# Kernel optimization log

Measured on AMD Instinct MI355X. Metric: run time of the kernel, lower is better.

The kernel has to match this reference:

```python
"""Four-layer hybrid bidirectional encoder trunk.

Inputs:  x (BATCH, SEQ, D_MODEL) float32, mem (BATCH, 256, D_MODEL) float32, plus weights.
Output:  (BATCH, SEQ, D_MODEL) float32.

Even layers: one pre-RMSNorm sub-layer whose single combined input projection feeds three
parallel head groups: (A) windowed grouped-query softmax attention (+-128 tokens, ALiBi,
per-head sink logit, banded 128-blocks), (B) bidirectional HGRN2 gated linear recurrence with
state expansion and layer-growing forget lower bound (chunkwise), (M) 4-head cross-attention
into the memory tokens. Odd layers: (C) bidirectional GLA with low-rank gate (chunkwise) and (M).
Every group output is multiplied by a SiLU gate path of its own width (Mamba-style widening),
the groups are concatenated and mapped back by one output projection, then added to the
residual stream. A final RMSNorm closes the trunk.
"""
import jax, jax.numpy as jnp
from jax import lax
import numpy as np

D_MODEL = 1024
BATCH = 4
SEQ = 4096
DEPTH = 4

N_Q_A = 8
N_KV_A = 2
HEAD_DIM_A = 64
W_A = N_Q_A * HEAD_DIM_A
W_KV_A = N_KV_A * HEAD_DIM_A
WINDOW = 128
BLOCK = 128
N_HEADS_B = 4
HEAD_DIM_B = 128
W_B = N_HEADS_B * HEAD_DIM_B
N_HEADS_C = 4
DK_C = 128
DV_C = 256
WK_C = N_HEADS_C * DK_C
WV_C = N_HEADS_C * DV_C
GATE_RANK = 16
GATE_TEMP = 16.0
N_MEM = 256
N_HEADS_M = 4
HEAD_DIM_M = 128
W_M = N_HEADS_M * HEAD_DIM_M

CHUNK = 16
EPS = 1e-6
MASK_VALUE = -1e30
MIN_GATE = 1e-30
N_EVEN = (DEPTH + 1) // 2
N_ODD = DEPTH // 2
EVEN_SIZES = (W_A, W_KV_A, W_KV_A, W_A, W_B, W_B, W_B, W_B, W_B, W_M, W_M)
ODD_SIZES = (WK_C, WK_C, WV_C, WV_C, GATE_RANK, GATE_RANK, W_M, W_M)
EVEN_IN = sum(EVEN_SIZES)
ODD_IN = sum(ODD_SIZES)
MIX_EVEN = W_A + W_B + W_M
MIX_ODD = WV_C + W_M


def rmsnorm(x, g):
    xf = x.astype(jnp.float32)
    y = xf * lax.rsqrt(jnp.mean(xf * xf, axis=-1, keepdims=True) + EPS)
    return (y * g.astype(jnp.float32)).astype(x.dtype)


def split_cols(t, sizes):
    return jnp.split(t, [int(s) for s in np.cumsum(sizes)[:-1]], axis=-1)


def split_heads(t, n_heads):
    B, T, W = t.shape
    return t.reshape(B, T, n_heads, W // n_heads).transpose(0, 2, 1, 3)


def merge_heads(t):
    B, H, T, d = t.shape
    return t.transpose(0, 2, 1, 3).reshape(B, T, H * d)


def group_rmsnorm(o, g, n_heads):
    B, T, W = o.shape
    y = rmsnorm(o.reshape(B, T, n_heads, W // n_heads), g.reshape(n_heads, W // n_heads))
    return y.reshape(B, T, W)


def alibi_slopes(n):
    return 2.0 ** (-8.0 * jnp.arange(1, n + 1, dtype=jnp.float32) / n)


def window_attention(q, k, v, sink):
    """q (B,Hq,T,d), k/v (B,Hkv,T,d), sink (Hq,). Each query sees keys with |t-s| <= WINDOW."""
    f32 = jnp.float32
    B, Hq, T, d = q.shape
    Hkv = k.shape[1]
    G = Hq // Hkv
    nb = T // BLOCK

    def key_blocks(t):
        tp = jnp.pad(t.astype(f32), ((0, 0), (0, 0), (BLOCK, BLOCK), (0, 0)))
        tp = tp.reshape(B, Hkv, nb + 2, BLOCK, d)
        return jnp.concatenate([tp[:, :, :-2], tp[:, :, 1:-1], tp[:, :, 2:]], axis=3)

    kb, vb = key_blocks(k), key_blocks(v)
    qb = q.astype(f32).reshape(B, Hkv, G, nb, BLOCK, d)
    s = jnp.einsum('bngcid,bncjd->bngcij', qb, kb) * (d ** -0.5)
    i = jnp.arange(BLOCK)[:, None]
    j = jnp.arange(3 * BLOCK)[None, :]
    dist = jnp.abs(i - j + BLOCK).astype(f32)
    kpos = (jnp.arange(nb)[:, None, None] - 1) * BLOCK + j[None]
    valid = (dist <= WINDOW)[None] & (kpos >= 0) & (kpos < T)
    slopes = alibi_slopes(Hq).reshape(Hkv, G, 1, 1, 1)
    s = jnp.where(valid, s - slopes * dist, MASK_VALUE)
    sk = sink.astype(f32).reshape(Hkv, G, 1, 1, 1)
    m = jnp.maximum(jnp.max(s, axis=-1, keepdims=True), sk)
    p = jnp.where(valid, jnp.exp(s - m), 0.0)
    denom = jnp.sum(p, axis=-1, keepdims=True) + jnp.exp(sk - m)
    o = jnp.einsum('bngcij,bncjd->bngcid', p, vb) / denom
    return o.reshape(B, Hq, T, d)


def chunked_gated_scan(q, k, v, log_f):
    """S_t = diag(f_t) S_{t-1} + k_t^T v_t ; o_t = q_t S_t, evaluated chunk by chunk.
    q,k,log_f (B,H,T,dk); v (B,H,T,dv) -> (B,H,T,dv) float32."""
    f32 = jnp.float32
    B, H, T, dk = q.shape
    dv = v.shape[-1]
    n = T // CHUNK

    def to_chunks(t):
        return t.astype(f32).reshape(B, H, n, CHUNK, t.shape[-1]).transpose(2, 0, 1, 3, 4)

    qc, kc, vc, gc = to_chunks(q), to_chunks(k), to_chunks(v), to_chunks(log_f)
    lower = jnp.tril(jnp.ones((CHUNK, CHUNK), dtype=bool))[:, :, None]

    def step(S, inp):
        qi, ki, vi, gi = inp
        b = jnp.cumsum(gi, axis=-2)
        b_last = b[:, :, -1:, :]
        o_inter = jnp.einsum('bhtk,bhkv->bhtv', qi * jnp.exp(b), S)
        diff = b[:, :, :, None, :] - b[:, :, None, :, :]
        decay = jnp.where(lower, jnp.exp(jnp.where(lower, diff, 0.0)), 0.0)
        A = jnp.einsum('bhtk,bhtsk,bhsk->bhts', qi, decay, ki)
        o_intra = jnp.einsum('bhts,bhsv->bhtv', A, vi)
        S_new = jnp.exp(b_last)[:, :, 0, :, None] * S + jnp.einsum(
            'bhsk,bhsv->bhkv', ki * jnp.exp(b_last - b), vi)
        return S_new, o_inter + o_intra

    S0 = jnp.zeros((B, H, dk, dv), f32)
    _, oc = lax.scan(step, S0, (qc, kc, vc, gc))
    return oc.transpose(1, 2, 0, 3, 4).reshape(B, H, T, dv)


def bidir_scan(q, k_fwd, k_bwd, v, lf_fwd, lf_bwd):
    """Sum of a left-to-right and a right-to-left scan with separate decays / input gates."""
    flip = lambda t: jnp.flip(t, axis=2)
    fwd = chunked_gated_scan(q, k_fwd, v, lf_fwd)
    bwd = flip(chunked_gated_scan(flip(q), flip(k_bwd), flip(v), flip(lf_bwd)))
    return fwd + bwd


def hgrn_forget(z, lb):
    """f = lb + (1-lb) sigmoid(z); returns (log f, 1 - f) in float32."""
    zf = z.astype(jnp.float32)
    f = lb + (1.0 - lb) * jax.nn.sigmoid(zf)
    log_f = jnp.log(jnp.maximum(f, MIN_GATE))
    k = (1.0 - lb) * jax.nn.sigmoid(-zf)
    return log_f, k


def memory_attention(q, mem_n, w_kv):
    """q (B,T,W_M), mem_n (B,N_MEM,D) -> (B,T,W_M); position-free cross-attention."""
    f32 = jnp.float32
    k, v = jnp.split(mem_n @ w_kv, 2, axis=-1)
    qh = split_heads(q, N_HEADS_M).astype(f32)
    kh = split_heads(k, N_HEADS_M).astype(f32)
    vh = split_heads(v, N_HEADS_M).astype(f32)
    p = jax.nn.softmax(jnp.einsum('bhtd,bhsd->bhts', qh, kh) * (HEAD_DIM_M ** -0.5), axis=-1)
    return merge_heads(jnp.einsum('bhts,bhsd->bhtd', p, vh)).astype(q.dtype)


def even_layer(x, g_norm, w_in, sink, lb, hgrn_g, w_out, mem_n, w_kv):
    h = rmsnorm(x, g_norm)
    qA, kA, vA, gA, qB, zBf, zBb, iB, gB, qM, gM = split_cols(h @ w_in, EVEN_SIZES)
    a = window_attention(split_heads(qA, N_Q_A), split_heads(kA, N_KV_A),
                         split_heads(vA, N_KV_A), sink)
    a = merge_heads(a).astype(x.dtype) * jax.nn.silu(gA)
    lf_f, k_f = hgrn_forget(zBf, lb[0])
    lf_b, k_b = hgrn_forget(zBb, lb[1])
    sh = lambda t: split_heads(t, N_HEADS_B)
    o = bidir_scan(sh(jax.nn.silu(qB)), sh(k_f), sh(k_b), sh(iB), sh(lf_f), sh(lf_b))
    o = group_rmsnorm(merge_heads(o).astype(x.dtype), hgrn_g, N_HEADS_B) * jax.nn.silu(gB)
    mo = memory_attention(qM, mem_n, w_kv) * jax.nn.silu(gM)
    return jnp.concatenate([a, o, mo], axis=-1) @ w_out


def odd_layer(x, g_norm, w_in, w_up, b_gate, gla_g, w_out, mem_n, w_kv):
    h = rmsnorm(x, g_norm)
    qC, kC, vC, gC, rf, rb, qM, gM = split_cols(h @ w_in, ODD_SIZES)
    lf_f = jax.nn.log_sigmoid((rf @ w_up[0] + b_gate[0]).astype(jnp.float32)) / GATE_TEMP
    lf_b = jax.nn.log_sigmoid((rb @ w_up[1] + b_gate[1]).astype(jnp.float32)) / GATE_TEMP
    sh = lambda t: split_heads(t, N_HEADS_C)
    kh = sh(kC)
    o = bidir_scan(sh(qC * (DK_C ** -0.5)), kh, kh, sh(vC), sh(lf_f), sh(lf_b))
    o = group_rmsnorm(merge_heads(o).astype(x.dtype), gla_g, N_HEADS_C) * jax.nn.silu(gC)
    mo = memory_attention(qM, mem_n, w_kv) * jax.nn.silu(gM)
    return jnp.concatenate([o, mo], axis=-1) @ w_out


def setup_inputs(seed: int = 0) -> dict:
    key = jax.random.key(seed)
    ks = jax.random.split(key, 18)
    nrm = lambda k, shape, scale: jax.random.normal(k, shape, jnp.float32) * scale
    return {
        "x": nrm(ks[0], (BATCH, SEQ, D_MODEL), 1.0),
        "mem": nrm(ks[1], (BATCH, N_MEM, D_MODEL), 1.0),
        "norm_even": 1.0 + nrm(ks[2], (N_EVEN, D_MODEL), 0.02),
        "w_in_even": nrm(ks[3], (N_EVEN, D_MODEL, EVEN_IN), D_MODEL ** -0.5),
        "sink": nrm(ks[4], (N_EVEN, N_Q_A), 0.5),
        "lb_param": nrm(ks[5], (N_EVEN, 2, W_B), 0.5),
        "hgrn_norm": 1.0 + nrm(ks[6], (N_EVEN, W_B), 0.02),
        "w_out_even": nrm(ks[7], (N_EVEN, MIX_EVEN, D_MODEL), MIX_EVEN ** -0.5),
        "norm_odd": 1.0 + nrm(ks[8], (N_ODD, D_MODEL), 0.02),
        "w_in_odd": nrm(ks[9], (N_ODD, D_MODEL, ODD_IN), D_MODEL ** -0.5),
        "w_gate_up": nrm(ks[10], (N_ODD, 2, GATE_RANK, WK_C), GATE_RANK ** -0.5),
        "b_gate": nrm(ks[11], (N_ODD, 2, WK_C), 0.1),
        "gla_norm": 1.0 + nrm(ks[12], (N_ODD, WV_C), 0.02),
        "w_out_odd": nrm(ks[13], (N_ODD, MIX_ODD, D_MODEL), MIX_ODD ** -0.5),
        "mem_norm": 1.0 + nrm(ks[14], (D_MODEL,), 0.02),
        "w_mem_kv": nrm(ks[15], (DEPTH, D_MODEL, 2 * W_M), D_MODEL ** -0.5),
        "final_norm": 1.0 + nrm(ks[16], (D_MODEL,), 0.02),
    }


def reference(x, mem, norm_even, w_in_even, sink, lb_param, hgrn_norm, w_out_even,
              norm_odd, w_in_odd, w_gate_up, b_gate, gla_norm, w_out_odd,
              mem_norm, w_mem_kv, final_norm):
    mem_n = rmsnorm(mem, mem_norm)
    lbs = jax.nn.softmax(lb_param.astype(jnp.float32), axis=0)
    lower = jnp.cumsum(lbs, axis=0) - lbs[0]
    for l in range(DEPTH):
        i = l // 2
        if l % 2 == 0:
            x = x + even_layer(x, norm_even[i], w_in_even[i], sink[i], lower[i],
                               hgrn_norm[i], w_out_even[i], mem_n, w_mem_kv[l])
        else:
            x = x + odd_layer(x, norm_odd[i], w_in_odd[i], w_gate_up[i], b_gate[i],
                              gla_norm[i], w_out_odd[i], mem_n, w_mem_kv[l])
    return rmsnorm(x, final_norm)
```

## Files before the change

### kernel.hip

```cpp
#include <hip/hip_runtime.h>
#include <cstdio>
#include <cstdint>

#ifndef TEST_MASK
#define TEST_MASK 0xFFFF
#endif
#ifndef USE_MFMA_ATTN
#define USE_MFMA_ATTN 1
#endif
#ifndef USE_MFMA_SCAN
#define USE_MFMA_SCAN 1
#endif
#ifndef USE_PG8
#define USE_PG8 1
#endif
#ifndef MK_ONE_LAUNCH
#define MK_ONE_LAUNCH 1
#endif

#define GAS __attribute__((address_space(1)))
#define LAS __attribute__((address_space(3)))
typedef unsigned short bf16;
typedef unsigned v4u __attribute__((ext_vector_type(4)));
typedef unsigned v2u __attribute__((ext_vector_type(2)));
typedef float f32x4 __attribute__((ext_vector_type(4)));
typedef GAS unsigned gu32;
#define RLX_AGENT __ATOMIC_RELAXED, __HIP_MEMORY_SCOPE_AGENT
#define LDS_WAIT() asm volatile("s_waitcnt lgkmcnt(0)" ::: "memory")
#define VM_WAIT() asm volatile("s_waitcnt vmcnt(0)" ::: "memory")

constexpr int NWAVES = 8, NTHR = 512;
constexpr int BATCH = 4, T = 4096, D = 1024, M = BATCH * T, DEPTH = 4;
constexpr int NMEM = 256;
constexpr int NP_E = 3328, NP_O = 2816, NMIX = 1536, NIN_E = 4864, NIN_O = 4352, NIN_O_SRC = 4128;
constexpr int E_QA = 0, E_KA = 512, E_VA = 640, E_QB = 768, E_ZF = 1280, E_ZB = 1792, E_IB = 2304, E_QM = 2816;
constexpr int O_QC = 0, O_KC = 512, O_VC = 1024, O_QM = 2048, O_RF = 2560, O_RB = 2576;
constexpr int X_GA = 0, X_GB = 512, X_GM = 1024, X_GC = 0;
constexpr float EPS = 1e-6f;

constexpr size_t MiB = 1u << 20;
constexpr size_t WS_CTL = 0, CTL_ZERO_BYTES = 1 * MiB;
constexpr size_t WS_WIN = 2 * MiB;
constexpr size_t WS_WOUT = 12 * MiB;
constexpr size_t WS_WKV = 24 * MiB;
constexpr size_t WS_MEMK = 32 * MiB;
constexpr size_t WS_MEMVT = 36 * MiB;
constexpr size_t WS_MEMN = 40 * MiB;
constexpr size_t WS_MIX = 43 * MiB;
constexpr size_t WS_P = 91 * MiB;
constexpr size_t WS_HN = 195 * MiB;
constexpr size_t WS_OE = 195 * MiB;
constexpr size_t WS_OO = 192 * MiB;
constexpr size_t WS_L_E = 195 * MiB, WS_OG_E = 227 * MiB;
constexpr size_t WS_L_O = 179 * MiB, WS_OG_O = 211 * MiB;
constexpr size_t WS_LOGD = 243 * MiB;
constexpr size_t WS_END = 256 * MiB;

constexpr int CW_BAR = 4096;

__device__ __forceinline__ float bf2f(bf16 v) { return __uint_as_float(((unsigned)v) << 16); }
__device__ __forceinline__ unsigned f2bf(float f) { unsigned u = __float_as_uint(f); return (u + 0x7fffu + ((u >> 16) & 1u)) >> 16; }
__device__ __forceinline__ unsigned pk2(float lo, float hi) { return f2bf(lo) | (f2bf(hi) << 16); }
__device__ __forceinline__ float wave_sum(float v) {
#pragma unroll
    for (int o = 1; o < 64; o <<= 1) v += __shfl_xor(v, o);
    return v;
}
__device__ __forceinline__ float wave_max(float v) {
#pragma unroll
    for (int o = 1; o < 64; o <<= 1) v = fmaxf(v, __shfl_xor(v, o));
    return v;
}
__device__ __forceinline__ float sigmoidf_(float z) { return 1.f / (1.f + __expf(-z)); }
__device__ __forceinline__ float siluf_(float z) { return z / (1.f + __expf(-z)); }

#define XB_TMO      128
#define XB_XCNT(j)  (256  + 64 * (j))
#define XB_XSUB(j)  (1280 + 64 * (j))
#define XB_XGEN(j)  (2304 + 64 * (j))
#define XB_TOP      3328
#define XB_TOPGEN   3392
#define XCD_BAR_WORDS 3456
#define XB_SPIN_CAP (1u << 22)
__device__ __forceinline__ unsigned xb_ld(unsigned* p)              { return __hip_atomic_load(p, __ATOMIC_RELAXED, __HIP_MEMORY_SCOPE_AGENT); }
__device__ __forceinline__ unsigned xb_add(unsigned* p, unsigned v) { return __hip_atomic_fetch_add(p, v, __ATOMIC_RELAXED, __HIP_MEMORY_SCOPE_AGENT); }
__device__ __forceinline__ unsigned xb_xcc_id() { return (unsigned)__builtin_amdgcn_s_getreg((3 << 11) | 20) & 0xFu; }
#define XB_SPIN(cond, bar) do { unsigned _sp = 0; while (cond) { __builtin_amdgcn_s_sleep(1); \
    if ((++_sp & 255u) == 0u) { if (xb_ld(&(bar)[XB_TMO])) break; if (_sp > XB_SPIN_CAP) { atomicAdd(&(bar)[XB_TMO], 1u); break; } } } } while (0)
struct XcdBarrier { unsigned* bar; unsigned x; volatile LAS unsigned* st; };
__device__ __forceinline__ XcdBarrier xcd_barrier_post(unsigned* bar, volatile LAS unsigned* st) {
    XcdBarrier b; b.bar = bar; b.x = xb_xcc_id(); b.st = st;
    if (threadIdx.x == 0) (void)xb_add(&bar[XB_XCNT(b.x)], 1u);
    return b;
}
__device__ __forceinline__ void xcd_barrier_complete(unsigned* bar, unsigned x, unsigned& nloc, unsigned& nx) {
    const unsigned G = gridDim.x * gridDim.y * gridDim.z;
    unsigned sum, cnt, mine, sp = 0u;
    for (;;) {
        sum = 0u; cnt = 0u; mine = 0u;
#pragma unroll
        for (unsigned j = 0; j < 16; ++j) { const unsigned c = xb_ld(&bar[XB_XCNT(j)]); sum += c; cnt += (c > 0u) ? 1u : 0u; mine = (j == x) ? c : mine; }
        if (sum == G) break;
        __builtin_amdgcn_s_sleep(1);
        if ((++sp & 255u) == 0u) { if (xb_ld(&bar[XB_TMO])) break; if (sp > XB_SPIN_CAP) { atomicAdd(&bar[XB_TMO], 1u); break; } }
    }
    nloc = mine > 0u ? mine : 1u; nx = cnt > 0u ? cnt : 1u;
}
__device__ __forceinline__ void xcd_barrier(const XcdBarrier& b) {
    asm volatile("s_waitcnt vmcnt(0)" ::: "memory");
    __syncthreads();
    if (threadIdx.x == 0) {
        unsigned* bar = b.bar; unsigned bx = b.x; asm volatile("" : "+s"(bar), "+s"(bx));
        __builtin_amdgcn_s_waitcnt(0);
        unsigned nloc = b.st[0], nx = b.st[1];
        if (nloc == 0u) { xcd_barrier_complete(bar, bx, nloc, nx); b.st[0] = nloc; b.st[1] = nx; }
        const unsigned old = xb_add(&bar[XB_XSUB(bx)], 1u);
        const unsigned gen = old / nloc;
        if (old + 1u == (gen + 1u) * nloc) {
            __builtin_amdgcn_fence(__ATOMIC_RELEASE, "agent");
            asm volatile("s_waitcnt vmcnt(0)" ::: "memory");
            const unsigned og = xb_add(&bar[XB_TOP], 1u);
            const unsigned tg = og / nx;
            if (og + 1u == (tg + 1u) * nx) xb_add(&bar[XB_TOPGEN], 1u);
            else XB_SPIN(xb_ld(&bar[XB_TOPGEN]) == tg, bar);
            __builtin_amdgcn_fence(__ATOMIC_ACQUIRE, "agent");
            xb_add(&bar[XB_XGEN(bx)], 1u);
            asm volatile("s_waitcnt vmcnt(0)" ::: "memory");
        } else {
            XB_SPIN(xb_ld(&bar[XB_XGEN(bx)]) == gen, bar);
            __builtin_amdgcn_fence(__ATOMIC_ACQUIRE, "agent");
            asm volatile("s_waitcnt vmcnt(0)" ::: "memory");
        }
    }
    __syncthreads();
}

constexpr int RING_BYTES = 139264;
constexpr int MISC_OFF = RING_BYTES + 320;
constexpr int LDS_BYTES = 147456;

struct Args { const float* in[17]; float* out; unsigned char* ws; int ph_lo, ph_hi; };
static_assert(sizeof(Args) == 17 * 8 + 8 + 8 + 8, "Args has no padding");

struct Ctx {
    LAS unsigned char* lds;
    int tid, lane, wave, G, bid;
    float* out; unsigned char* ws;
};

__device__ __forceinline__ void transpose_item(const float* W, int K, int N, bf16* WT, int k0, int n0, int drow0, LAS float* scr, int lane) {
    asm volatile("" : "+v"(lane));
#pragma unroll 8
    for (int i = 0; i < 32; ++i) { const int kk = 2 * i + (lane >> 5); scr[kk * 33 + (lane & 31)] = W[(size_t)(k0 + kk) * N + n0 + (lane & 31)]; }
    LDS_WAIT(); asm volatile("" ::: "memory");
    const int c = lane & 7;
#pragma unroll
    for (int j = 0; j < 4; ++j) { const int n = (lane >> 3) + 8 * j; const LAS float* s = scr + (8 * c) * 33 + n;
        v4u o; o.x = pk2(s[0 * 33], s[1 * 33]); o.y = pk2(s[2 * 33], s[3 * 33]); o.z = pk2(s[4 * 33], s[5 * 33]); o.w = pk2(s[6 * 33], s[7 * 33]);
        *(GAS v4u*)(WT + (size_t)(drow0 + n) * K + k0 + 8 * c) = o; }
    LDS_WAIT(); asm volatile("" ::: "memory");
}
__device__ __forceinline__ int map_even(int n0) {
    if (n0 < 768) return n0;
    if (n0 < 1280) return NP_E + X_GA + (n0 - 768);
    if (n0 < 3328) return E_QB + (n0 - 1280);
    if (n0 < 3840) return NP_E + X_GB + (n0 - 3328);
    if (n0 < 4352) return E_QM + (n0 - 3840);
    return NP_E + X_GM + (n0 - 4352);
}
__device__ __forceinline__ int map_odd(int n0) {
    if (n0 < 2048) return n0;
    if (n0 < 3072) return NP_O + X_GC + (n0 - 2048);
    if (n0 < 3104) return O_RF + (n0 - 3072);
    if (n0 < 3616) return O_QM + (n0 - 3104);
    return NP_O + X_GM + (n0 - 3616);
}
__device__ __forceinline__ int win_items(int l) { return (l & 1) ? (16 * (NIN_O_SRC / 32) + 224) : (16 * (NIN_E / 32)); }
__device__ __forceinline__ void win_item(const Ctx& C, const float* w_even, const float* w_odd, int l, int it, LAS float* scr) {
    bf16* WT = (bf16*)(C.ws + WS_WIN);
    if (l & 1) {
        const int nconv = 16 * (NIN_O_SRC / 32);
        if (it < nconv) { const int nb = it % (NIN_O_SRC / 32), kb = it / (NIN_O_SRC / 32);
            transpose_item(w_odd + (size_t)(l >> 1) * D * NIN_O_SRC, D, NIN_O_SRC, WT, kb * 64, nb * 32, map_odd(nb * 32), scr, C.lane); }
        else { const int r = 2592 + (it - nconv);
            GAS v4u* p = (GAS v4u*)(WT + (size_t)r * D); v4u z = {0u, 0u, 0u, 0u}; p[C.lane] = z; p[C.lane + 64] = z; }
    } else {
        const int nb = it % (NIN_E / 32), kb = it / (NIN_E / 32);
        transpose_item(w_even + (size_t)(l >> 1) * D * NIN_E, D, NIN_E, WT, kb * 64, nb * 32, map_even(nb * 32), scr, C.lane);
    }
}
__device__ __forceinline__ void rms_row_to_bf16(const float* xrow, const float* g, bf16* orow, int lane) {
    asm volatile("" : "+v"(lane));
    const GAS f32x4* xr = (const GAS f32x4*)xrow + lane; const GAS f32x4* gr = (const GAS f32x4*)g + lane;
    f32x4 v[4]; float s = 0.f;
#pragma unroll
    for (int j = 0; j < 4; ++j) { v[j] = xr[64 * j]; s += (v[j].x * v[j].x + v[j].y * v[j].y) + (v[j].z * v[j].z + v[j].w * v[j].w); }
    const float rstd = 1.f / sqrtf(wave_sum(s) * (1.f / D) + EPS);
    GAS unsigned long long* o8 = (GAS unsigned long long*)orow + lane;
#pragma unroll
    for (int j = 0; j < 4; ++j) { const f32x4 gg = gr[64 * j];
        o8[64 * j] = (unsigned long long)pk2(v[j].x * rstd * gg.x, v[j].y * rstd * gg.y) | ((unsigned long long)pk2(v[j].z * rstd * gg.z, v[j].w * rstd * gg.w) << 32); }
}
__device__ __forceinline__ void rms_row_to_f32(const float* xrow, const float* g, float* orow, int lane) {
    asm volatile("" : "+v"(lane));
    const GAS f32x4* xr = (const GAS f32x4*)xrow + lane; const GAS f32x4* gr = (const GAS f32x4*)g + lane;
    f32x4 v[4]; float s = 0.f;
#pragma unroll
    for (int j = 0; j < 4; ++j) { v[j] = xr[64 * j]; s += (v[j].x * v[j].x + v[j].y * v[j].y) + (v[j].z * v[j].z + v[j].w * v[j].w); }
    const float rstd = 1.f / sqrtf(wave_sum(s) * (1.f / D) + EPS);
    GAS f32x4* o = (GAS f32x4*)orow + lane;
#pragma unroll
    for (int j = 0; j < 4; ++j) { const f32x4 gg = gr[64 * j]; o[64 * j] = v[j] * rstd * gg; }
}

__device__ __forceinline__ void phase_prep(const Ctx& C, const Args& A) {
    LAS float* scr = (LAS float*)(C.lds + C.wave * 16384);
    const int gw = C.bid * NWAVES + C.wave, NGW = C.G * NWAVES;
    constexpr int I_OUT = (1536 / 64) * (1024 / 32), I_KV = (1024 / 64) * (1024 / 32);
    const int I_IN = win_items(0);
    const int total = 4 * I_OUT + 4 * I_KV + I_IN + 1024 + M;
    for (int it = gw; it < total; it += NGW) {
        int r = it;
        if (r < 4 * I_OUT) { const int l = r / I_OUT; r -= l * I_OUT; const int nb = r % 32, kb = r / 32;
            const float* W = (l & 1) ? A.in[13] + (size_t)(l >> 1) * 1536 * 1024 : A.in[7] + (size_t)(l >> 1) * 1536 * 1024;
            transpose_item(W, 1536, 1024, (bf16*)(C.ws + WS_WOUT) + (size_t)l * 1024 * 1536, kb * 64, nb * 32, nb * 32, scr, C.lane); continue; }
        r -= 4 * I_OUT;
        if (r < 4 * I_KV) { const int l = r / I_KV; r -= l * I_KV; const int nb = r % 32, kb = r / 32;
            transpose_item(A.in[15] + (size_t)l * 1024 * 1024, 1024, 1024, (bf16*)(C.ws + WS_WKV) + (size_t)l * 1024 * 1024, kb * 64, nb * 32, nb * 32, scr, C.lane); continue; }
        r -= 4 * I_KV;
        if (r < I_IN) { win_item(C, A.in[3], A.in[9], 0, r, scr); continue; }
        r -= I_IN;
        if (r < 1024) { rms_row_to_bf16(A.in[1] + (size_t)r * D, A.in[14], (bf16*)(C.ws + WS_MEMN) + (size_t)r * D, C.lane); continue; }
        r -= 1024;
        rms_row_to_bf16(A.in[0] + (size_t)r * D, A.in[2], (bf16*)(C.ws + WS_HN) + (size_t)r * D, C.lane);
    }
}

namespace pg8 {
#define PG8_LAS __attribute__((address_space(3)))
typedef unsigned short bf16_t;
typedef short bf16x8 __attribute__((ext_vector_type(8)));
typedef float f32x4 __attribute__((ext_vector_type(4)));
typedef unsigned u32x4 __attribute__((ext_vector_type(4)));
constexpr int BM = 256, BK = 64, HALF = 128, HTB = HALF * BK * 2  , STAGE_BYTES = 8 * HTB, NXCD = 8, WGM = 8;

__host__ __device__ __forceinline__ int lds_byte(int r, int c) { const int st = (r >> 4) * 2 + (c >> 5), rr = r & 15, cc = c & 31, ob = rr * 64 + cc * 2; return st * 1024 + (ob ^ (((ob >> 9) & 1) << 5)); }
__host__ __device__ __forceinline__ void stage_rc(int b, int& R, int& C) { const int st = b / 1024, sb = b % 1024, swz = sb ^ (((sb >> 9) & 1) << 5); R = (st >> 1) * 16 + swz / 64; C = (st & 1) * 32 + (swz % 64) / 2; }
__host__ __device__ __forceinline__ int perm32(int rho) { const int n = rho >> 4, i = rho & 15; return 8 * (i >> 2) + 4 * n + (i & 3); }

struct Unit { int pm, pn; };
struct Gemm { const bf16_t* A; const bf16_t* Bt; int M, N, K; };

struct StaticOrder {
    int nM, nN, nwg, G, c;
    __host__ __device__ void init(int M, int N, int G_, int c_) { nM = M / BM; nN = N / BM; nwg = nM * nN; G = G_; c = c_; }
    __host__ __device__ bool next(int i, Unit& u) const {
        const long L = (long)i * G + c; if (L >= nwg) return false;
        int wgid = (int)L; { const int q = nwg / NXCD, r = nwg % NXCD, xcd = wgid % NXCD, off = wgid / NXCD; wgid = (xcd < r ? xcd * (q + 1) : r * (q + 1) + (xcd - r) * q) + off; }
        const int nig = WGM * nN, gid = wgid / nig, fm = gid * WGM, gsz = (nM - fm) < WGM ? (nM - fm) : WGM;
        u.pm = fm + ((wgid % nig) % gsz); u.pn = (wgid % nig) / gsz; return true;
    }
    __device__ __forceinline__ void a_ready(const Unit&) const {}
    __device__ __forceinline__ void done(const Unit&) const {}
};

__device__ __forceinline__ unsigned cvt_pk_bf16(float lo, float hi) { unsigned r; asm volatile("v_cvt_pk_bf16_f32 %0, %1, %2" : "=v"(r) : "v"(lo), "v"(hi)); return r; }

template <class Epi, class Sched, bool ALIGN_EPI = false, bool SP2 = false>
__device__ __forceinline__ void gemm_phase(PG8_LAS unsigned char* lds, const Gemm g, const Sched& S, const Epi& E) {
    int tid = threadIdx.x; asm volatile("" : "+v"(tid));
    const int wid = __builtin_amdgcn_readfirstlane(tid >> 6), lane = tid & 63, wr = wid >> 2, wc = wid & 3, fr = lane & 15, fq = lane >> 4;
    const int K = g.K, nt = K / BK;
    unsigned voffA[2], voffB[2];
#pragma unroll
    for (int i = 0; i < 2; ++i) { int R, C; stage_rc(tid * 16 + i * 8192, R, C); const int Rb = Epi::PERM ? ((R & ~31) + perm32(R & 31)) : R;
        voffA[i] = (unsigned)(R * K + C) * 2u; voffB[i] = (unsigned)(Rb * K + C) * 2u; }
    const size_t kstep = (size_t)(BK * 2);
    const size_t hstep = (size_t)HALF * K * 2;
    const size_t tstep = 2 * hstep;
    const unsigned ldsw = (unsigned)wid * 1024u;
    const int aoff = lds_byte(wr * 64 + fr, fq * 8), boff = lds_byte(wc * 32 + fr, fq * 8);
#define PG8_SA(b, h) (((b) * 2 + (h)) * HTB)
#define PG8_SB(b, h) ((4 + (b) * 2 + (h)) * HTB)
#define PG8_STAGE(bufoff, gbase, voff) do { _Pragma("unroll") for (int _i = 0; _i < 2; ++_i) \
        __builtin_amdgcn_global_load_lds((const unsigned*)((const char*)(gbase) + (voff)[_i]), (PG8_LAS unsigned*)(lds + (bufoff) + ldsw + _i * 8192), 16, 0, 0); } while (0)
#define PG8_LDA(dst, b, h) do { _Pragma("unroll") for (int m = 0; m < 4; ++m) _Pragma("unroll") for (int k = 0; k < 2; ++k) dst[m][k] = *(const PG8_LAS bf16x8*)(lds + PG8_SA(b, h) + aoff + m * 2048 + k * 1024); } while (0)
#define PG8_LDB(dst, b, h) do { _Pragma("unroll") for (int n = 0; n < 2; ++n) _Pragma("unroll") for (int k = 0; k < 2; ++k) dst[n][k] = *(const PG8_LAS bf16x8*)(lds + PG8_SB(b, h) + boff + n * 2048 + k * 1024); } while (0)
#define PG8_MMA(ai, bj, At, Bt) do { __builtin_amdgcn_s_setprio(1); _Pragma("unroll") for (int m = 0; m < 4; ++m) _Pragma("unroll") for (int n = 0; n < 2; ++n) _Pragma("unroll") for (int k = 0; k < 2; ++k) \
        acc[ai][bj][m][n] = __builtin_amdgcn_mfma_f32_16x16x32_bf16(Bt[n][k], At[m][k], acc[ai][bj][m][n], 0, 0, 0); __builtin_amdgcn_s_setprio(0); } while (0)
#define PG8_WAIT_V(n) asm volatile("s_waitcnt vmcnt(" #n ")" ::: "memory")
#define PG8_WAIT_L(n) asm volatile("s_waitcnt lgkmcnt(" #n ")" ::: "memory")
#define PG8_BAR __builtin_amdgcn_s_barrier()
#define PG8_SCHED __builtin_amdgcn_sched_barrier(0)
    Unit cur, nxt; int ui = 0;
    if (!S.next(0, cur)) return;
    f32x4 acc[2][2][4][2];
#pragma unroll
    for (int a = 0; a < 2; ++a)
#pragma unroll
        for (int b = 0; b < 2; ++b)
#pragma unroll
            for (int m = 0; m < 4; ++m)
#pragma unroll
                for (int n = 0; n < 2; ++n) acc[a][b][m][n] = (f32x4){0.f, 0.f, 0.f, 0.f};
    bf16x8 At[4][2], B0[2][2], B1[2][2];
    const char* cA = (const char*)g.A + (size_t)cur.pm * tstep; const char* cB = (const char*)g.Bt + (size_t)cur.pn * tstep;
    S.a_ready(cur);
    if constexpr (SP2) {
        PG8_STAGE(PG8_SB(0, 0), cB, voffB); PG8_STAGE(PG8_SB(0, 1), cB + hstep, voffB); PG8_STAGE(PG8_SA(0, 0), cA, voffA); PG8_STAGE(PG8_SA(0, 1), cA + hstep, voffA);
        if (wr == 1) PG8_BAR;
        PG8_WAIT_V(2); PG8_BAR;
        PG8_STAGE(PG8_SB(1, 0), cB + kstep, voffB); PG8_STAGE(PG8_SA(1, 0), cA + kstep, voffA); PG8_STAGE(PG8_SB(1, 1), cB + hstep + kstep, voffB);
        PG8_WAIT_V(6); PG8_BAR;
    } else {
        PG8_STAGE(PG8_SB(0, 0), cB, voffB); PG8_STAGE(PG8_SA(0, 0), cA, voffA); PG8_STAGE(PG8_SB(0, 1), cB + hstep, voffB); PG8_STAGE(PG8_SA(0, 1), cA + hstep, voffA);
        if (wr == 1) PG8_BAR;
        PG8_WAIT_V(4); PG8_BAR;
        PG8_STAGE(PG8_SB(1, 0), cB + kstep, voffB); PG8_STAGE(PG8_SA(1, 0), cA + kstep, voffA); PG8_STAGE(PG8_SB(1, 1), cB + hstep + kstep, voffB);
        PG8_WAIT_V(6); PG8_BAR;
    }
    for (;;) {
        const bool has_next = S.next(ui + 1, nxt);
        const char* nA = has_next ? (const char*)g.A + (size_t)nxt.pm * tstep : cA; const char* nB = has_next ? (const char*)g.Bt + (size_t)nxt.pn * tstep : cB;
        for (int t = 0; t < nt; t += 2) {
            const bool last = (t == nt - 2);
            const char* a1 = cA + (size_t)(t + 1) * kstep;
            const char* a2 = last ? nA : cA + (size_t)(t + 2) * kstep; const char* b2 = last ? nB : cB + (size_t)(t + 2) * kstep;
            const char* a3 = a2 + kstep; const char* b3 = b2 + kstep;
            if (last && has_next) S.a_ready(nxt);
            if constexpr (SP2) {
            PG8_LDB(B0, 0, 0); PG8_LDB(B1, 0, 1); PG8_SCHED; PG8_LDA(At, 0, 0); PG8_STAGE(PG8_SA(1, 1), a1 + hstep, voffA);
            PG8_WAIT_V(8); PG8_WAIT_L(0); PG8_BAR; PG8_MMA(0, 0, At, B0); PG8_MMA(0, 1, At, B1); PG8_BAR; PG8_SCHED;
            PG8_LDA(At, 0, 1); PG8_STAGE(PG8_SB(0, 0), b2, voffB); PG8_STAGE(PG8_SB(0, 1), b2 + hstep, voffB); PG8_STAGE(PG8_SA(0, 0), a2, voffA);
            PG8_WAIT_V(8); PG8_WAIT_L(0); PG8_BAR; PG8_MMA(1, 0, At, B0); PG8_MMA(1, 1, At, B1); PG8_BAR; PG8_SCHED;
            PG8_LDB(B0, 1, 0); PG8_LDB(B1, 1, 1); PG8_SCHED; PG8_LDA(At, 1, 0); PG8_STAGE(PG8_SA(0, 1), a2 + hstep, voffA);
            PG8_WAIT_V(8); PG8_WAIT_L(0); PG8_BAR; PG8_MMA(0, 0, At, B0); PG8_MMA(0, 1, At, B1); PG8_BAR; PG8_SCHED;
            PG8_LDA(At, 1, 1); PG8_STAGE(PG8_SB(1, 0), b3, voffB); PG8_STAGE(PG8_SB(1, 1), b3 + hstep, voffB); PG8_STAGE(PG8_SA(1, 0), a3, voffA);
            PG8_WAIT_V(8); PG8_WAIT_L(0); PG8_BAR; PG8_MMA(1, 0, At, B0); PG8_MMA(1, 1, At, B1); PG8_BAR; PG8_SCHED;
            } else {
            PG8_LDB(B0, 0, 0); PG8_SCHED; PG8_LDA(At, 0, 0); PG8_STAGE(PG8_SA(1, 1), a1 + hstep, voffA);
            PG8_WAIT_L(8); PG8_BAR; PG8_WAIT_L(0); PG8_MMA(0, 0, At, B0); PG8_BAR; PG8_SCHED;
            PG8_LDB(B1, 0, 1); PG8_STAGE(PG8_SB(0, 0), b2, voffB);
            PG8_BAR; PG8_WAIT_L(0); PG8_MMA(0, 1, At, B1); PG8_BAR;
            PG8_LDA(At, 0, 1); PG8_STAGE(PG8_SA(0, 0), a2, voffA);
            PG8_BAR; PG8_WAIT_L(0); PG8_MMA(1, 0, At, B0); PG8_BAR; PG8_SCHED;
            PG8_STAGE(PG8_SB(0, 1), b2 + hstep, voffB);
            PG8_WAIT_V(6); PG8_BAR; PG8_MMA(1, 1, At, B1); PG8_BAR;
            PG8_LDB(B0, 1, 0); PG8_SCHED; PG8_LDA(At, 1, 0); PG8_STAGE(PG8_SA(0, 1), a2 + hstep, voffA);
            PG8_WAIT_L(8); PG8_BAR; PG8_WAIT_L(0); PG8_MMA(0, 0, At, B0); PG8_BAR; PG8_SCHED;
            PG8_LDB(B1, 1, 1); PG8_STAGE(PG8_SB(1, 0), b3, voffB);
            PG8_BAR; PG8_WAIT_L(0); PG8_MMA(0, 1, At, B1); PG8_BAR;
            PG8_LDA(At, 1, 1); PG8_STAGE(PG8_SA(1, 0), a3, voffA);
            PG8_BAR; PG8_WAIT_L(0); PG8_MMA(1, 0, At, B0); PG8_BAR; PG8_SCHED;
            PG8_STAGE(PG8_SB(1, 1), b3 + hstep, voffB);
            PG8_WAIT_V(6); PG8_BAR; PG8_MMA(1, 1, At, B1); PG8_BAR;
            }
        }
        if constexpr (ALIGN_EPI) { if (wr == 0) PG8_BAR; }
        if constexpr (!Epi::AFTER_DRAIN) { E(acc, cur, wr, wc, fr, fq); S.done(cur); }
        if (!has_next) break;
#pragma unroll
        for (int a = 0; a < 2; ++a)
#pragma unroll
            for (int b = 0; b < 2; ++b)
#pragma unroll
                for (int m = 0; m < 4; ++m)
#pragma unroll
                    for (int n = 0; n < 2; ++n) acc[a][b][m][n] = (f32x4){0.f, 0.f, 0.f, 0.f};
        cur = nxt; cA = nA; cB = nB; ++ui;
        if constexpr (ALIGN_EPI) { if (wr == 1) PG8_BAR; }
    }
    PG8_WAIT_V(0);
    if constexpr (!ALIGN_EPI) { if (wr == 0) PG8_BAR; }
    PG8_BAR;
    if constexpr (Epi::AFTER_DRAIN) { E.fused(acc, cur, wr, wc, fr, fq, lds, wid, lane); S.done(cur); }
#undef PG8_SA
#undef PG8_SB
#undef PG8_STAGE
#undef PG8_LDA
#undef PG8_LDB
#undef PG8_MMA
#undef PG8_WAIT_V
#undef PG8_WAIT_L
#undef PG8_BAR
#undef PG8_SCHED
}

struct EpiProj {
    static constexpr bool PERM = true, AFTER_DRAIN = false;
    bf16_t* P; bf16_t* MIXp; int np_cols; int npt;
    __device__ __forceinline__ void operator()(const f32x4 (&acc)[2][2][4][2], const Unit& u, int wr, int wc, int fr, int fq) const {
        const int row0 = u.pm * BM + wr * 64 + fr;
        bf16_t* base; int ldc, colt;
        if (u.pn < npt) { base = P; ldc = np_cols; colt = u.pn * BM; } else { base = MIXp; ldc = 1536; colt = (u.pn - npt) * BM; }
        const int col0 = colt + wc * 32 + 8 * fq;
#pragma unroll
        for (int ai = 0; ai < 2; ++ai)
#pragma unroll
            for (int m = 0; m < 4; ++m) { bf16_t* rowp = base + (size_t)(row0 + ai * HALF + m * 16) * ldc + col0;
#pragma unroll
                for (int bj = 0; bj < 2; ++bj) { const f32x4 v0 = acc[ai][bj][m][0], v1 = acc[ai][bj][m][1];
                    u32x4 w; w.x = cvt_pk_bf16(v0[0], v0[1]); w.y = cvt_pk_bf16(v0[2], v0[3]); w.z = cvt_pk_bf16(v1[0], v1[1]); w.w = cvt_pk_bf16(v1[2], v1[3]);
                    *(u32x4*)(rowp + bj * HALF) = w; } }
    }
};
struct EpiResidF32 {
    static constexpr bool PERM = false, AFTER_DRAIN = false;
    const float* xi; float* xo;
    __device__ __forceinline__ void operator()(const f32x4 (&acc)[2][2][4][2], const Unit& u, int wr, int wc, int fr, int fq) const {
        const int col0 = u.pn * BM + wc * 32 + 4 * fq;
#pragma unroll
        for (int ai = 0; ai < 2; ++ai)
#pragma unroll
            for (int m = 0; m < 4; ++m) { const size_t off = (size_t)(u.pm * BM + ai * HALF + wr * 64 + m * 16 + fr) * 1024 + col0;
#pragma unroll
                for (int bj = 0; bj < 2; ++bj)
#pragma unroll
                    for (int n = 0; n < 2; ++n) { const f32x4 b = *(const f32x4*)(xi + off + bj * HALF + n * 16); *(f32x4*)(xo + off + bj * HALF + n * 16) = b + acc[ai][bj][m][n]; } }
    }
};
}

template <class Epi>
__device__ __forceinline__ void gemm_naive(const Ctx& C, const bf16* A, int lda, const bf16* Bt, int ldb, int Mr, int Nr, int K, int tile0, int tstride, const Epi& E) {
    LAS float* As = (LAS float*)C.lds;
    LAS float* Bs = As + 32 * 132;
    const int tid = C.tid, ty = tid >> 4, tx = tid & 15;
    const int nMt = Mr / 128, nNt = Nr / 128, ntiles = nMt * nNt;
    for (int tile = tile0; tile < ntiles; tile += tstride) {
        const int tm = tile % nMt, tn = tile / nMt;
        float acc[4][8];
#pragma unroll
        for (int i = 0; i < 4; ++i)
#pragma unroll
            for (int j = 0; j < 8; ++j) acc[i][j] = 0.f;
        const int lr = tid >> 2, lk = (tid & 3) * 8;
        for (int k0 = 0; k0 < K; k0 += 32) {
            const v4u av = *(const GAS v4u*)(A + (size_t)(tm * 128 + lr) * lda + k0 + lk);
            const v4u bv = *(const GAS v4u*)(Bt + (size_t)(tn * 128 + lr) * ldb + k0 + lk);
            __syncthreads();
#pragma unroll
            for (int j = 0; j < 4; ++j) {
                As[(lk + 2 * j) * 132 + lr] = __uint_as_float(av[j] << 16); As[(lk + 2 * j + 1) * 132 + lr] = __uint_as_float(av[j] & 0xffff0000u);
                Bs[(lk + 2 * j) * 132 + lr] = __uint_as_float(bv[j] << 16); Bs[(lk + 2 * j + 1) * 132 + lr] = __uint_as_float(bv[j] & 0xffff0000u);
            }
            __syncthreads();
#pragma unroll 2
            for (int k = 0; k < 32; ++k) {
                const f32x4 a = *(const LAS f32x4*)(As + k * 132 + ty * 4);
                const f32x4 b0 = *(const LAS f32x4*)(Bs + k * 132 + tx * 8), b1 = *(const LAS f32x4*)(Bs + k * 132 + tx * 8 + 4);
#pragma unroll
                for (int i = 0; i < 4; ++i) {
                    acc[i][0] += a[i] * b0[0]; acc[i][1] += a[i] * b0[1]; acc[i][2] += a[i] * b0[2]; acc[i][3] += a[i] * b0[3];
                    acc[i][4] += a[i] * b1[0]; acc[i][5] += a[i] * b1[1]; acc[i][6] += a[i] * b1[2]; acc[i][7] += a[i] * b1[3];
                }
            }
        }
#pragma unroll
        for (int i = 0; i < 4; ++i) E(tm * 128 + ty * 4 + i, tn * 128 + tx * 8, acc[i]);
    }
    __syncthreads();
}
struct EpiStoreBf16 {
    bf16* O; int ldc;
    __device__ __forceinline__ void operator()(int m, int n0, const float (&v)[8]) const {
        v4u w; w.x = pk2(v[0], v[1]); w.y = pk2(v[2], v[3]); w.z = pk2(v[4], v[5]); w.w = pk2(v[6], v[7]);
        *(GAS v4u*)(O + (size_t)m * ldc + n0) = w; }
};
struct EpiInProj {
    bf16* P; bf16* MIX; int NP;
    __device__ __forceinline__ void operator()(int m, int n0, const float (&v)[8]) const {
        v4u w; w.x = pk2(v[0], v[1]); w.y = pk2(v[2], v[3]); w.z = pk2(v[4], v[5]); w.w = pk2(v[6], v[7]);
        if (n0 < NP) *(GAS v4u*)(P + (size_t)m * NP + n0) = w; else *(GAS v4u*)(MIX + (size_t)m * NMIX + (n0 - NP)) = w; }
};
struct EpiResid {
    const float* xi; float* xo;
    __device__ __forceinline__ void operator()(int m, int n0, const float (&v)[8]) const {
        const f32x4 a = *(const GAS f32x4*)(xi + (size_t)m * D + n0), b = *(const GAS f32x4*)(xi + (size_t)m * D + n0 + 4);
        f32x4 o0 = {a[0] + v[0], a[1] + v[1], a[2] + v[2], a[3] + v[3]}, o1 = {b[0] + v[4], b[1] + v[5], b[2] + v[6], b[3] + v[7]};
        *(GAS f32x4*)(xo + (size_t)m * D + n0) = o0; *(GAS f32x4*)(xo + (size_t)m * D + n0 + 4) = o1; }
};

__device__ __forceinline__ float dot8(const v4u w, const LAS float* q) {
    const f32x4 q0 = *(const LAS f32x4*)q, q1 = *(const LAS f32x4*)(q + 4);
    return (__uint_as_float(w[0] << 16) * q0[0] + __uint_as_float(w[0] & 0xffff0000u) * q0[1]) + (__uint_as_float(w[1] << 16) * q0[2] + __uint_as_float(w[1] & 0xffff0000u) * q0[3])
         + (__uint_as_float(w[2] << 16) * q1[0] + __uint_as_float(w[2] & 0xffff0000u) * q1[1]) + (__uint_as_float(w[3] << 16) * q1[2] + __uint_as_float(w[3] & 0xffff0000u) * q1[3]);
}
__device__ __forceinline__ void naive_winattn_item(const Ctx& C, const float* sink, int item, LAS float* pw) {
    const bf16* P = (const bf16*)(C.ws + WS_P); bf16* MIX = (bf16*)(C.ws + WS_MIX);
    int lane = C.lane; asm volatile("" : "+v"(lane));
    const int hq = item & 7, m = item >> 3, t = m & (T - 1), b = m >> 12, n = hq >> 2;
    const float slope = exp2f(-(float)(hq + 1)), sk = sink[hq];
    LAS float* qs = pw + 320;
    qs[lane] = bf2f(P[(size_t)m * NP_E + E_QA + hq * 64 + lane]);
    LDS_WAIT(); asm volatile("" ::: "memory");
    float mx = -3e38f;
#pragma unroll 1
    for (int i = 0; i < 5; ++i) {
        const int j = lane + 64 * i, s = t - 128 + j; const bool valid = (j <= 256) && (s >= 0) && (s < T);
        float acc = -3e38f;
        if (valid) { const GAS v4u* kp = (const GAS v4u*)(P + (size_t)(b * T + s) * NP_E + E_KA + n * 64); acc = 0.f;
#pragma unroll
            for (int jj = 0; jj < 8; ++jj) acc += dot8(kp[jj], qs + 8 * jj);
            acc = acc * 0.125f - slope * fabsf((float)(t - s)); mx = fmaxf(mx, acc); }
        if (j <= 256) pw[j] = acc;
    }
    mx = fmaxf(wave_max(mx), sk);
    LDS_WAIT(); asm volatile("" ::: "memory");
    float sum = 0.f;
#pragma unroll 1
    for (int i = 0; i < 5; ++i) { const int j = lane + 64 * i; if (j <= 256) { const float sc = pw[j]; const float p = (sc > -1e38f) ? __expf(sc - mx) : 0.f; sum += p; pw[j] = p; } }
    sum = wave_sum(sum) + __expf(sk - mx);
    LDS_WAIT(); asm volatile("" ::: "memory");
    float o = 0.f;
    for (int j = 0; j <= 256; ++j) { const int s = t - 128 + j; if (s < 0 || s >= T) continue;
        o += pw[j] * bf2f(P[(size_t)(b * T + s) * NP_E + E_VA + n * 64 + lane]); }
    o /= sum;
    bf16* gp = MIX + (size_t)m * NMIX + X_GA + hq * 64 + lane;
    *gp = (bf16)f2bf(o * siluf_(bf2f(*gp)));
    LDS_WAIT(); asm volatile("" ::: "memory");
}
__device__ __forceinline__ void naive_memattn_item(const Ctx& C, int l, int item, LAS float* pw) {
    const int NP = (l & 1) ? NP_O : NP_E, QOFF = (l & 1) ? O_QM : E_QM;
    const bf16* P = (const bf16*)(C.ws + WS_P); bf16* MIX = (bf16*)(C.ws + WS_MIX);
    const bf16* MK = (const bf16*)(C.ws + WS_MEMK) + (size_t)l * 1024 * 512; const bf16* MVT = (const bf16*)(C.ws + WS_MEMVT) + (size_t)l * 512 * 1024;
    int lane = C.lane; asm volatile("" : "+v"(lane));
    const int h = item & 3, m = item >> 2, b = m >> 12;
    LAS float* qs = pw + 320;
    qs[lane] = bf2f(P[(size_t)m * NP + QOFF + h * 128 + lane]); qs[lane + 64] = bf2f(P[(size_t)m * NP + QOFF + h * 128 + lane + 64]);
    LDS_WAIT(); asm volatile("" ::: "memory");
    float mx = -3e38f;
#pragma unroll 1
    for (int i = 0; i < 4; ++i) { const int s = lane + 64 * i;
        const GAS v4u* kp = (const GAS v4u*)(MK + (size_t)(b * NMEM + s) * 512 + h * 128); float acc = 0.f;
#pragma unroll
        for (int jj = 0; jj < 16; ++jj) acc += dot8(kp[jj], qs + 8 * jj);
        acc *= 0.08838834764831845f; mx = fmaxf(mx, acc); pw[s] = acc; }
    mx = wave_max(mx);
    LDS_WAIT(); asm volatile("" ::: "memory");
    float sum = 0.f;
#pragma unroll 1
    for (int i = 0; i < 4; ++i) { const int s = lane + 64 * i; const float p = __expf(pw[s] - mx); sum += p; pw[s] = p; }
    sum = wave_sum(sum);
    LDS_WAIT(); asm volatile("" ::: "memory");
#pragma unroll 1
    for (int dd = 0; dd < 2; ++dd) { const int d = lane + 64 * dd; const bf16* vp = MVT + (size_t)(h * 128 + d) * 1024 + b * NMEM; float o = 0.f;
#pragma unroll 4
        for (int s = 0; s < NMEM; s += 8) o += dot8(*(const GAS v4u*)(vp + s), pw + s);
        o /= sum;
        bf16* gp = MIX + (size_t)m * NMIX + X_GM + h * 128 + d;
        *gp = (bf16)f2bf(o * siluf_(bf2f(*gp))); }
    LDS_WAIT(); asm volatile("" ::: "memory");
}
template <int ODD>
__device__ __forceinline__ void naive_scan_item(const Ctx& C, const float* lbp, const float* wgu, const float* bgp, int l, int item, LAS float* scr) {
    constexpr int DV = ODD ? 256 : 128, NCG = DV / 32, NP = ODD ? NP_O : NP_E, VOFF = ODD ? O_VC : E_IB, TS = 8;
    int lane = C.lane; asm volatile("" : "+v"(lane));
    const int li = l >> 1, kh = lane >> 5;
    const int cg = item % NCG, h = (item / NCG) & 3, b = item / (NCG * 4);
    const bf16* P = (const bf16*)(C.ws + WS_P);
    float* O = (float*)(C.ws + (ODD ? WS_OO : WS_OE));
    LAS float* fq = scr; LAS float* fk = scr + TS * 128; LAS float* ff = scr + 2 * TS * 128;
    const int col = h * DV + cg * 32 + (lane & 31);
    for (int dir = 0; dir < 2; ++dir) {
        float lbv[2] = {0.f, 0.f}, bg[2] = {0.f, 0.f};
#pragma unroll
        for (int c = 0; c < 2; ++c) { const int ch = h * 128 + lane + 64 * c;
            if (!ODD) { if (li == 1) { const float p0 = lbp[(0 * 2 + dir) * 512 + ch], p1 = lbp[(1 * 2 + dir) * 512 + ch]; lbv[c] = 1.f / (1.f + __expf(p0 - p1)); } }
            else bg[c] = bgp[(li * 2 + dir) * 512 + ch]; }
        const float* wup = wgu + (size_t)(li * 2 + dir) * 16 * 512 + h * 128 + lane;
        float S[64];
#pragma unroll
        for (int k = 0; k < 64; ++k) S[k] = 0.f;
        for (int tb = 0; tb < T; tb += TS) {
#pragma unroll 1
            for (int s = 0; s < TS; ++s) { const int t = dir ? (T - 1 - (tb + s)) : (tb + s); const size_t m = (size_t)b * T + t; const bf16* row = P + m * NP;
#pragma unroll
                for (int c = 0; c < 2; ++c) { const int k = lane + 64 * c, ch = h * 128 + k; float qv, kv, fv;
                    if (!ODD) { const float z = bf2f(row[(dir ? E_ZB : E_ZF) + ch]); const float sg = sigmoidf_(z);
                        fv = lbv[c] + (1.f - lbv[c]) * sg; kv = (1.f - lbv[c]) * (1.f - sg); qv = siluf_(bf2f(row[E_QB + ch])); }
                    else { float pre = bg[c];
#pragma unroll
                        for (int r = 0; r < 16; ++r) pre += bf2f(row[(dir ? O_RB : O_RF) + r]) * wup[r * 512 + 64 * c];
                        const float ls = fminf(pre, 0.f) - log1pf(__expf(-fabsf(pre)));
                        fv = __expf(ls * (1.f / 16.f)); kv = bf2f(row[O_KC + ch]); qv = bf2f(row[O_QC + ch]) * 0.08838834764831845f; }
                    fq[s * 128 + k] = qv; fk[s * 128 + k] = kv; ff[s * 128 + k] = fv; } }
            LDS_WAIT(); asm volatile("" ::: "memory");
#pragma unroll 1
            for (int s = 0; s < TS; ++s) { const int t = dir ? (T - 1 - (tb + s)) : (tb + s); const size_t m = (size_t)b * T + t;
                const float v = bf2f(P[m * NP + VOFF + col]); float o = 0.f;
                const LAS float* pf = ff + s * 128 + kh * 64; const LAS float* pk = fk + s * 128 + kh * 64; const LAS float* pq = fq + s * 128 + kh * 64;
#pragma unroll
                for (int k4 = 0; k4 < 16; ++k4) { const f32x4 f4 = *(const LAS f32x4*)(pf + 4 * k4), k4v = *(const LAS f32x4*)(pk + 4 * k4), q4 = *(const LAS f32x4*)(pq + 4 * k4);
#pragma unroll
                    for (int e = 0; e < 4; ++e) { S[4 * k4 + e] = f4[e] * S[4 * k4 + e] + k4v[e] * v; o += q4[e] * S[4 * k4 + e]; }
                    if ((k4 & 3) == 3) asm volatile("" ::: "memory"); }
                o += __shfl_xor(o, 32);
                float* op = O + m * (4 * DV) + col;
                if (kh == 0) { if (dir) *op += o; else *op = o; } }
            LDS_WAIT(); asm volatile("" ::: "memory");
        }
    }
}
template <int ODD>
__device__ __forceinline__ void naive_gnorm_item(const Ctx& C, const float* gw_, int l, int item) {
    constexpr int DV = ODD ? 256 : 128, NC = DV / 64, GOFF = ODD ? X_GC : X_GB;
    int lane = C.lane; asm volatile("" : "+v"(lane));
    const int li = l >> 1, h = item & 3, m = item >> 2;
    const float* O = (const float*)(C.ws + (ODD ? WS_OO : WS_OE)) + (size_t)m * (4 * DV) + h * DV;
    const float* g = gw_ + li * (4 * DV) + h * DV;
    bf16* MIX = (bf16*)(C.ws + WS_MIX) + (size_t)m * NMIX + GOFF + h * DV;
    float v[NC]; float s = 0.f;
#pragma unroll
    for (int c = 0; c < NC; ++c) { v[c] = O[lane + 64 * c]; s += v[c] * v[c]; }
    const float rstd = 1.f / sqrtf(wave_sum(s) * (1.f / DV) + EPS);
#pragma unroll
    for (int c = 0; c < NC; ++c) { bf16* gp = MIX + lane + 64 * c; *gp = (bf16)f2bf(v[c] * rstd * g[lane + 64 * c] * siluf_(bf2f(*gp))); }
}

namespace scan {
typedef short bf16x8 __attribute__((ext_vector_type(8)));
typedef short s16x4 __attribute__((ext_vector_type(4)));
typedef float f32x16 __attribute__((ext_vector_type(16)));
typedef float f32x2_t __attribute__((ext_vector_type(2)));
typedef __bf16 bf16x2_t __attribute__((ext_vector_type(2)));
typedef short v4i16_t __attribute__((ext_vector_type(4)));
__device__ __forceinline__ unsigned cvtpk(float lo, float hi) { f32x2_t v = {lo, hi}; bf16x2_t b = __builtin_convertvector(v, bf16x2_t); return __builtin_bit_cast(unsigned, b); }
__device__ __forceinline__ s16x4 trd(const LAS unsigned char* p) { return __builtin_bit_cast(s16x4, __builtin_amdgcn_ds_read_tr16_b64_v4i16((LAS v4i16_t*)p)); }
#define SC_MFMA(a, b, c) __builtin_amdgcn_mfma_f32_32x32x16_bf16((a), (b), (c), 0, 0, 0)
__device__ __forceinline__ bf16x8 pack8(const f32x16& x, int s) {
    v4u p; p.x = cvtpk(x[8 * s + 0], x[8 * s + 1]); p.y = cvtpk(x[8 * s + 2], x[8 * s + 3]); p.z = cvtpk(x[8 * s + 4], x[8 * s + 5]); p.w = cvtpk(x[8 * s + 6], x[8 * s + 7]);
    return __builtin_bit_cast(bf16x8, p);
}
__device__ __forceinline__ float expc(float x) { return __expf(fminf(x, 80.f)); }

template <int ODD> struct Geo {
    static constexpr int NH = ODD ? 1 : 2, DVH = ODD ? 256 : 128, KH = 128 * NH, NHG = 4 / NH, SCLEN = ODD ? 256 : 128, NSC = T / SCLEN, NCH = SCLEN / 32;
    static constexpr int NP = ODD ? NP_O : NP_E, QOFF = ODD ? O_QC : E_QB, VOFF = ODD ? O_VC : E_IB, GOFF = ODD ? X_GC : X_GB;
    static constexpr int RSB = KH * 4;
    static constexpr int RSK = KH * 2 + 16;
    static constexpr int RST = KH * 2 + 64;
    static constexpr int RSV = 512 + 64;
    static constexpr int RSO = 260 * 4;
    static constexpr int OFF_B = 0, OFF_Q1 = 34816, OFF_Q2 = OFF_Q1 + 32 * RSK, OFF_K2 = OFF_Q2 + 32 * RSK, OFF_W = OFF_K2 + 32 * RSK, OFF_V = OFF_W + 32 * RST, OFF_D = OFF_V + 32 * RSV, OFF_END = OFF_D + 1024;
    static_assert(OFF_END <= RING_BYTES, "scan LDS map");
    static constexpr size_t L_ITEM = (size_t)DVH * 128;
};
struct ScanPtrs { const bf16* P; bf16* MIX; bf16* L; float* LOGD; bf16* OG; const float* lbp; const float* wgu; const float* bgp; const float* gnw; };

template <int ODD, int MODE>
__device__ __forceinline__ void scan_item(const Ctx& C, const ScanPtrs& sp, int li, int b, int hg, int sc, int dir0) {
    typedef Geo<ODD> G;
    const int tid = C.tid, wave = C.wave; int lane = C.lane; asm volatile("" : "+v"(lane));
    const int r = lane & 31, h = lane >> 5, i16 = lane & 15, q4 = i16 >> 2, p4 = i16 & 3, g1 = (lane >> 4) & 1;
    const int hh = wave / (8 / G::NH), h0 = hg * G::NH;
    const int kc0 = hh * 128, vcol0 = wave * 32;
    LAS unsigned char* lds = C.lds;
    const int sc0 = sc * G::SCLEN;
    const bf16* Pb = sp.P + (size_t)b * T * G::NP;
    f32x16 S[4];
    for (int dd = 0; dd < (MODE ? 2 : 1); ++dd) {
        const int dir = MODE ? dd : dir0;
        float lbv = 0.f, bgv = 0.f, wupv[16]; float logd_acc = 0.f;
        if (tid < G::KH) {
            const int ch = h0 * 128 + tid;
            if (!ODD) { if (li == 1) { const float p0 = sp.lbp[(0 * 2 + dir) * 512 + ch], p1 = sp.lbp[(1 * 2 + dir) * 512 + ch]; lbv = 1.f / (1.f + __expf(p0 - p1)); } }
            else { bgv = sp.bgp[(li * 2 + dir) * 512 + ch];
#pragma unroll
                for (int rr = 0; rr < 16; ++rr) wupv[rr] = sp.wgu[((size_t)(li * 2 + dir) * 16 + rr) * 512 + ch]; }
        }
        if (MODE) { const bf16* Lp = sp.L + ((((size_t)(b * 4 + h0 + hh) * G::NSC + sc) * 2 + dir) * G::L_ITEM) + (size_t)((vcol0 - hh * G::DVH) + r) * 128;
#pragma unroll
            for (int kt = 0; kt < 4; ++kt)
#pragma unroll
                for (int g4 = 0; g4 < 4; ++g4) { const v2u w = *(const GAS v2u*)(Lp + 32 * kt + 8 * g4 + 4 * h);
                    S[kt][4 * g4 + 0] = __uint_as_float(w.x << 16); S[kt][4 * g4 + 1] = __uint_as_float(w.x & 0xffff0000u); S[kt][4 * g4 + 2] = __uint_as_float(w.y << 16); S[kt][4 * g4 + 3] = __uint_as_float(w.y & 0xffff0000u); } }
        else {
#pragma unroll
            for (int kt = 0; kt < 4; ++kt)
#pragma unroll
                for (int e = 0; e < 16; ++e) S[kt][e] = 0.f; }
#pragma unroll 1
        for (int ci = 0; ci < G::NCH; ++ci) {
            const int tbase = dir ? (sc0 + G::SCLEN - 1 - 32 * ci) : (sc0 + 32 * ci); const int tstep = dir ? -1 : 1;
            if (tid < G::KH) {
                float bacc = 0.f;
#pragma unroll 4
                for (int i = 0; i < 32; ++i) { const bf16* row = Pb + (size_t)(tbase + tstep * i) * G::NP; float gl;
                    if (!ODD) { const float z = bf2f(row[(dir ? E_ZB : E_ZF) + h0 * 128 + tid]); const float f = lbv + (1.f - lbv) * sigmoidf_(z); gl = __logf(fmaxf(f, 1e-30f)); }
                    else { const v4u r0 = *(const GAS v4u*)(row + (dir ? O_RB : O_RF)), r1 = *(const GAS v4u*)(row + (dir ? O_RB : O_RF) + 8); float pre = bgv;
#pragma unroll
                        for (int e = 0; e < 4; ++e) { pre += __uint_as_float(r0[e] << 16) * wupv[2 * e] + __uint_as_float(r0[e] & 0xffff0000u) * wupv[2 * e + 1];
                                                      pre += __uint_as_float(r1[e] << 16) * wupv[8 + 2 * e] + __uint_as_float(r1[e] & 0xffff0000u) * wupv[8 + 2 * e + 1]; }
                        gl = (fminf(pre, 0.f) - __logf(1.f + __expf(-fabsf(pre)))) * (1.f / 16.f); }
                    bacc += gl; *(LAS float*)(lds + G::OFF_B + i * G::RSB + tid * 4) = bacc; }
                *(LAS float*)(lds + G::OFF_D + tid * 4) = __expf(bacc); logd_acc += bacc;
            }
            __syncthreads();
            for (int u = tid; u < 32 * G::KH / 8; u += NTHR) {
                const int i = u / (G::KH / 8), c8 = (u % (G::KH / 8)) * 8; const bf16* row = Pb + (size_t)(tbase + tstep * i) * G::NP;
                const f32x4 b0 = *(const LAS f32x4*)(lds + G::OFF_B + i * G::RSB + c8 * 4), b1 = *(const LAS f32x4*)(lds + G::OFF_B + i * G::RSB + c8 * 4 + 16);
                const f32x4 r0 = *(const LAS f32x4*)(lds + G::OFF_B + 15 * G::RSB + c8 * 4), r1 = *(const LAS f32x4*)(lds + G::OFF_B + 15 * G::RSB + c8 * 4 + 16);
                const f32x4 e0 = *(const LAS f32x4*)(lds + G::OFF_B + 31 * G::RSB + c8 * 4), e1 = *(const LAS f32x4*)(lds + G::OFF_B + 31 * G::RSB + c8 * 4 + 16);
                float bb[8] = {b0[0], b0[1], b0[2], b0[3], b1[0], b1[1], b1[2], b1[3]}, rr[8] = {r0[0], r0[1], r0[2], r0[3], r1[0], r1[1], r1[2], r1[3]}, ee[8] = {e0[0], e0[1], e0[2], e0[3], e1[0], e1[1], e1[2], e1[3]};
                float kk[8], qq[8];
                if (!ODD) { const v4u zv = *(const GAS v4u*)(row + (dir ? E_ZB : E_ZF) + h0 * 128 + c8);
                    float lb8[8];
#pragma unroll
                    for (int e = 0; e < 8; ++e) { lb8[e] = 0.f; if (li == 1) { const int ch = h0 * 128 + c8 + e; lb8[e] = 1.f / (1.f + __expf(sp.lbp[(0 * 2 + dir) * 512 + ch] - sp.lbp[(1 * 2 + dir) * 512 + ch])); } }
#pragma unroll
                    for (int e = 0; e < 4; ++e) { kk[2 * e] = (1.f - lb8[2 * e]) * (1.f - sigmoidf_(__uint_as_float(zv[e] << 16))); kk[2 * e + 1] = (1.f - lb8[2 * e + 1]) * (1.f - sigmoidf_(__uint_as_float(zv[e] & 0xffff0000u))); }
                    if (MODE) { const v4u qv = *(const GAS v4u*)(row + E_QB + h0 * 128 + c8);
#pragma unroll
                        for (int e = 0; e < 4; ++e) { qq[2 * e] = siluf_(__uint_as_float(qv[e] << 16)); qq[2 * e + 1] = siluf_(__uint_as_float(qv[e] & 0xffff0000u)); } } }
                else { const v4u kv = *(const GAS v4u*)(row + O_KC + h0 * 128 + c8);
#pragma unroll
                    for (int e = 0; e < 4; ++e) { kk[2 * e] = __uint_as_float(kv[e] << 16); kk[2 * e + 1] = __uint_as_float(kv[e] & 0xffff0000u); }
                    if (MODE) { const v4u qv = *(const GAS v4u*)(row + O_QC + h0 * 128 + c8);
#pragma unroll
                        for (int e = 0; e < 4; ++e) { qq[2 * e] = __uint_as_float(qv[e] << 16) * 0.08838834764831845f; qq[2 * e + 1] = __uint_as_float(qv[e] & 0xffff0000u) * 0.08838834764831845f; } } }
                v4u w;
                w.x = cvtpk(kk[0] * __expf(ee[0] - bb[0]), kk[1] * __expf(ee[1] - bb[1])); w.y = cvtpk(kk[2] * __expf(ee[2] - bb[2]), kk[3] * __expf(ee[3] - bb[3]));
                w.z = cvtpk(kk[4] * __expf(ee[4] - bb[4]), kk[5] * __expf(ee[5] - bb[5])); w.w = cvtpk(kk[6] * __expf(ee[6] - bb[6]), kk[7] * __expf(ee[7] - bb[7]));
                *(LAS v4u*)(lds + G::OFF_W + i * G::RST + c8 * 2) = w;
                if (MODE) {
                    float dl[8];
#pragma unroll
                    for (int e = 0; e < 8; ++e) dl[e] = bb[e] - rr[e];
                    w.x = cvtpk(qq[0] * __expf(bb[0]), qq[1] * __expf(bb[1])); w.y = cvtpk(qq[2] * __expf(bb[2]), qq[3] * __expf(bb[3]));
                    w.z = cvtpk(qq[4] * __expf(bb[4]), qq[5] * __expf(bb[5])); w.w = cvtpk(qq[6] * __expf(bb[6]), qq[7] * __expf(bb[7]));
                    *(LAS v4u*)(lds + G::OFF_Q1 + i * G::RSK + c8 * 2) = w;
                    w.x = cvtpk(qq[0] * expc(dl[0]), qq[1] * expc(dl[1])); w.y = cvtpk(qq[2] * expc(dl[2]), qq[3] * expc(dl[3]));
                    w.z = cvtpk(qq[4] * expc(dl[4]), qq[5] * expc(dl[5])); w.w = cvtpk(qq[6] * expc(dl[6]), qq[7] * expc(dl[7]));
                    *(LAS v4u*)(lds + G::OFF_Q2 + i * G::RSK + c8 * 2) = w;
                    w.x = cvtpk(kk[0] * expc(-dl[0]), kk[1] * expc(-dl[1])); w.y = cvtpk(kk[2] * expc(-dl[2]), kk[3] * expc(-dl[3]));
                    w.z = cvtpk(kk[4] * expc(-dl[4]), kk[5] * expc(-dl[5])); w.w = cvtpk(kk[6] * expc(-dl[6]), kk[7] * expc(-dl[7]));
                    *(LAS v4u*)(lds + G::OFF_K2 + i * G::RSK + c8 * 2) = w;
                }
            }
            for (int u = tid; u < 32 * 32; u += NTHR) { const int i = u >> 5, c8 = (u & 31) * 8;
                *(LAS v4u*)(lds + G::OFF_V + i * G::RSV + c8 * 2) = *(const GAS v4u*)(Pb + (size_t)(tbase + tstep * i) * G::NP + G::VOFF + h0 * G::DVH + c8); }
            __syncthreads();
            f32x16 o;
            if (MODE) {
#pragma unroll
                for (int e = 0; e < 16; ++e) o[e] = 0.f;
#pragma unroll
                for (int kt = 0; kt < 4; ++kt)
#pragma unroll
                    for (int st = 0; st < 2; ++st) { const LAS unsigned char* qp = lds + G::OFF_Q1 + r * G::RSK + (kc0 + 32 * kt + 16 * st + 4 * h) * 2;
                        const s16x4 lo = *(const LAS s16x4*)qp, hi = *(const LAS s16x4*)(qp + 16);
                        const bf16x8 a = __builtin_shufflevector(lo, hi, 0, 1, 2, 3, 4, 5, 6, 7);
                        o = SC_MFMA(a, pack8(S[kt], st), o); }
                f32x16 at;
#pragma unroll
                for (int e = 0; e < 16; ++e) at[e] = 0.f;
#pragma unroll
                for (int ks = 0; ks < 8; ++ks) { const bf16x8 a = *(const LAS bf16x8*)(lds + G::OFF_K2 + r * G::RSK + (kc0 + 16 * ks + 8 * h) * 2), bq = *(const LAS bf16x8*)(lds + G::OFF_Q2 + r * G::RSK + (kc0 + 16 * ks + 8 * h) * 2);
                    at = SC_MFMA(a, bq, at); }
#pragma unroll
                for (int e = 0; e < 16; ++e) { const int srow = (e & 3) + 8 * (e >> 2) + 4 * h; at[e] = (srow <= r) ? at[e] : 0.f; }
#pragma unroll
                for (int st = 0; st < 2; ++st) { const LAS unsigned char* vp = lds + G::OFF_V + (16 * st + 4 * h + q4) * G::RSV + (vcol0 + 16 * g1 + 4 * p4) * 2;
                    const s16x4 lo = trd(vp), hi = trd(vp + 8 * G::RSV);
                    const bf16x8 bv = __builtin_shufflevector(lo, hi, 0, 1, 2, 3, 4, 5, 6, 7);
                    o = SC_MFMA(pack8(at, st), bv, o); }
            }
#pragma unroll
            for (int kt = 0; kt < 4; ++kt)
#pragma unroll
                for (int g4 = 0; g4 < 4; ++g4) { const f32x4 dv = *(const LAS f32x4*)(lds + G::OFF_D + (kc0 + 32 * kt + 8 * g4 + 4 * h) * 4);
#pragma unroll
                    for (int e = 0; e < 4; ++e) S[kt][4 * g4 + e] *= dv[e]; }
#pragma unroll
            for (int st = 0; st < 2; ++st) { const LAS unsigned char* vp = lds + G::OFF_V + (16 * st + 8 * h + q4) * G::RSV + (vcol0 + 16 * g1 + 4 * p4) * 2;
                const s16x4 vlo = trd(vp), vhi = trd(vp + 4 * G::RSV);
                const bf16x8 bv = __builtin_shufflevector(vlo, vhi, 0, 1, 2, 3, 4, 5, 6, 7);
#pragma unroll
                for (int kt = 0; kt < 4; ++kt) { const LAS unsigned char* wp = lds + G::OFF_W + (16 * st + 8 * h + q4) * G::RST + (kc0 + 32 * kt + 16 * g1 + 4 * p4) * 2;
                    const s16x4 wlo = trd(wp), whi = trd(wp + 4 * G::RST);
                    const bf16x8 aw = __builtin_shufflevector(wlo, whi, 0, 1, 2, 3, 4, 5, 6, 7);
                    S[kt] = SC_MFMA(aw, bv, S[kt]); } }
            if (MODE) {
#pragma unroll
                for (int e = 0; e < 16; ++e) *(LAS float*)(lds + G::OFF_B + ((e & 3) + 8 * (e >> 2) + 4 * h) * G::RSO + (vcol0 + r) * 4) = o[e];
                __syncthreads();
                { const int i = tid >> 4, seg = tid & 15, vc = seg * 16; const size_t m = (size_t)b * T + (tbase + tstep * i);
                  float v[16];
#pragma unroll
                  for (int e4 = 0; e4 < 4; ++e4) { const f32x4 x = *(const LAS f32x4*)(lds + G::OFF_B + i * G::RSO + (vc + 4 * e4) * 4); v[4 * e4] = x[0]; v[4 * e4 + 1] = x[1]; v[4 * e4 + 2] = x[2]; v[4 * e4 + 3] = x[3]; }
                  bf16* og = sp.OG + m * (G::NHG * 256) + hg * 256 + vc;
                  if (dd == 0) { v4u w0, w1; w0.x = cvtpk(v[0], v[1]); w0.y = cvtpk(v[2], v[3]); w0.z = cvtpk(v[4], v[5]); w0.w = cvtpk(v[6], v[7]); w1.x = cvtpk(v[8], v[9]); w1.y = cvtpk(v[10], v[11]); w1.z = cvtpk(v[12], v[13]); w1.w = cvtpk(v[14], v[15]);
                      *(GAS v4u*)og = w0; *(GAS v4u*)(og + 8) = w1; }
                  else { const v4u w0 = *(const GAS v4u*)og, w1 = *(const GAS v4u*)(og + 8); float ss = 0.f;
#pragma unroll
                      for (int e = 0; e < 4; ++e) { v[2 * e] += __uint_as_float(w0[e] << 16); v[2 * e + 1] += __uint_as_float(w0[e] & 0xffff0000u); v[8 + 2 * e] += __uint_as_float(w1[e] << 16); v[8 + 2 * e + 1] += __uint_as_float(w1[e] & 0xffff0000u); }
#pragma unroll
                      for (int e = 0; e < 16; ++e) ss += v[e] * v[e];
#pragma unroll
                      for (int o_ = 1; o_ < G::DVH / 16; o_ <<= 1) ss += __shfl_xor(ss, o_);
                      const float rstd = 1.f / sqrtf(ss * (1.f / G::DVH) + EPS);
                      bf16* mp = sp.MIX + m * NMIX + G::GOFF + h0 * G::DVH + vc; const float* gwp = sp.gnw + li * (4 * G::DVH) + h0 * G::DVH + vc;
                      const v4u g0 = *(const GAS v4u*)mp, g1v = *(const GAS v4u*)(mp + 8); float gt[16];
#pragma unroll
                      for (int e = 0; e < 4; ++e) { gt[2 * e] = __uint_as_float(g0[e] << 16); gt[2 * e + 1] = __uint_as_float(g0[e] & 0xffff0000u); gt[8 + 2 * e] = __uint_as_float(g1v[e] << 16); gt[8 + 2 * e + 1] = __uint_as_float(g1v[e] & 0xffff0000u); }
#pragma unroll
                      for (int e = 0; e < 16; ++e) v[e] = v[e] * rstd * gwp[e] * siluf_(gt[e]);
                      v4u w0o, w1o; w0o.x = cvtpk(v[0], v[1]); w0o.y = cvtpk(v[2], v[3]); w0o.z = cvtpk(v[4], v[5]); w0o.w = cvtpk(v[6], v[7]); w1o.x = cvtpk(v[8], v[9]); w1o.y = cvtpk(v[10], v[11]); w1o.z = cvtpk(v[12], v[13]); w1o.w = cvtpk(v[14], v[15]);
                      *(GAS v4u*)mp = w0o; *(GAS v4u*)(mp + 8) = w1o; }
                }
            }
            __syncthreads();
        }
        if (!MODE) {
            bf16* Lp = sp.L + ((((size_t)(b * 4 + h0 + hh) * G::NSC + sc) * 2 + dir) * G::L_ITEM) + (size_t)((vcol0 - hh * G::DVH) + r) * 128;
#pragma unroll
            for (int kt = 0; kt < 4; ++kt)
#pragma unroll
                for (int g4 = 0; g4 < 4; ++g4) { v2u w; w.x = cvtpk(S[kt][4 * g4], S[kt][4 * g4 + 1]); w.y = cvtpk(S[kt][4 * g4 + 2], S[kt][4 * g4 + 3]); *(GAS v2u*)(Lp + 32 * kt + 8 * g4 + 4 * h) = w; }
            if (tid < G::KH) sp.LOGD[(((size_t)(b * 4 + h0 + (tid >> 7)) * G::NSC + sc) * 2 + dir) * 128 + (tid & 127)] = logd_acc;
        }
        if (MODE) { asm volatile("s_waitcnt vmcnt(0)" ::: "memory"); __syncthreads(); }
    }
}

template <int ODD, int MODE>
__device__ __forceinline__ void scan_item2(const Ctx& C, const ScanPtrs& sp, int li, int b, int hg, int sc, int dir0) {
    typedef Geo<ODD> G;
    constexpr int NU = G::KH / 128;
    constexpr int UPR = G::KH / 8;
    constexpr int OFF_WUP = G::OFF_D + 1024;
    static_assert(OFF_WUP + 16 * 512 + 512 <= RING_BYTES, "scan LDS map (wup)");
    const int tid0 = C.tid, wave = C.wave; int lane0 = C.lane; asm volatile("" : "+v"(lane0));
    int tid = tid0, lane = lane0; int r = lane & 31, h = lane >> 5, i16 = lane & 15, q4 = i16 >> 2, p4 = i16 & 3, g1 = (lane >> 4) & 1;
    const int hh = wave / (8 / G::NH), h0 = hg * G::NH;
    const int kc0 = hh * 128, vcol0 = wave * 32;
    LAS unsigned char* lds = C.lds;
    const int sc0 = sc * G::SCLEN;
    const bf16* Pb = sp.P + (size_t)b * T * G::NP;
    int uc8 = (tid % UPR) * 8, ui0 = tid / UPR;
    int vi0 = tid >> 5, vc8 = (tid & 31) * 8;
    int ei = tid >> 4, evc = (tid & 15) * 16;
    f32x16 S[4];
    for (int dd = 0; dd < (MODE ? 2 : 1); ++dd) {
        const int dir = MODE ? dd : dir0;
        float lb8[8]; float logd8[8];
#pragma unroll
        for (int e = 0; e < 8; ++e) { lb8[e] = 0.f; logd8[e] = 0.f; }
        if (!ODD) { if (li == 1) {
#pragma unroll
            for (int e = 0; e < 8; ++e) { const int ch = h0 * 128 + uc8 + e; lb8[e] = 1.f / (1.f + __expf(sp.lbp[(0 * 2 + dir) * 512 + ch] - sp.lbp[(1 * 2 + dir) * 512 + ch])); } } }
        else {
            for (int u = tid; u < 16 * 128; u += NTHR) *(LAS float*)(lds + OFF_WUP + u * 4) = sp.wgu[((size_t)(li * 2 + dir) * 16 + (u >> 7)) * 512 + h0 * 128 + (u & 127)];
            if (tid < 128) *(LAS float*)(lds + OFF_WUP + 16 * 512 + tid * 4) = sp.bgp[(li * 2 + dir) * 512 + h0 * 128 + tid];
        }
        if (MODE) { const bf16* Lp = sp.L + ((((size_t)(b * 4 + h0 + hh) * G::NSC + sc) * 2 + dir) * G::L_ITEM) + (size_t)((vcol0 - hh * G::DVH) + r) * 128;
#pragma unroll
            for (int kt = 0; kt < 4; ++kt)
#pragma unroll
                for (int g4 = 0; g4 < 4; ++g4) { const v2u w = *(const GAS v2u*)(Lp + 32 * kt + 8 * g4 + 4 * h);
                    S[kt][4 * g4 + 0] = __uint_as_float(w.x << 16); S[kt][4 * g4 + 1] = __uint_as_float(w.x & 0xffff0000u); S[kt][4 * g4 + 2] = __uint_as_float(w.y << 16); S[kt][4 * g4 + 3] = __uint_as_float(w.y & 0xffff0000u); } }
        else {
#pragma unroll
            for (int kt = 0; kt < 4; ++kt)
#pragma unroll
                for (int e = 0; e < 16; ++e) S[kt][e] = 0.f; }
        v4u pz[NU], pq[NU], pv[2], pr[2], pog[2] = {{0u, 0u, 0u, 0u}, {0u, 0u, 0u, 0u}}, pgt[2] = {{0u, 0u, 0u, 0u}, {0u, 0u, 0u, 0u}};
#define SCAN_TOK(ci_, i_) (dir ? (sc0 + G::SCLEN - 1 - 32 * (ci_) - (i_)) : (sc0 + 32 * (ci_) + (i_)))
#define SCAN_LOAD(ci_) do { \
            _Pragma("unroll") for (int jj = 0; jj < NU; ++jj) { const bf16* row = Pb + (size_t)SCAN_TOK(ci_, ui0 + jj * (NTHR / UPR)) * G::NP; \
                pz[jj] = *(const GAS v4u*)(row + (ODD ? O_KC : (dir ? E_ZB : E_ZF)) + h0 * 128 + uc8); \
                if (MODE) pq[jj] = *(const GAS v4u*)(row + G::QOFF + h0 * 128 + uc8); \
                if (ODD) { pr[0] = *(const GAS v4u*)(row + (dir ? O_RB : O_RF)); pr[1] = *(const GAS v4u*)(row + (dir ? O_RB : O_RF) + 8); } } \
            _Pragma("unroll") for (int jj = 0; jj < 2; ++jj) pv[jj] = *(const GAS v4u*)(Pb + (size_t)SCAN_TOK(ci_, vi0 + 16 * jj) * G::NP + G::VOFF + h0 * G::DVH + vc8); \
            } while (0)
#define SCAN_LOAD_EPI(ci_) do { if (MODE && dd == 1) { const size_t m_ = (size_t)b * T + SCAN_TOK(ci_, ei); const bf16* og_ = sp.OG + m_ * (G::NHG * 256) + hg * 256 + evc; const bf16* mp_ = sp.MIX + m_ * NMIX + G::GOFF + h0 * G::DVH + evc; \
                pog[0] = *(const GAS v4u*)og_; pog[1] = *(const GAS v4u*)(og_ + 8); pgt[0] = *(const GAS v4u*)mp_; pgt[1] = *(const GAS v4u*)(mp_ + 8); } } while (0)
        if (ODD) __syncthreads();
        SCAN_LOAD(0); SCAN_LOAD_EPI(0);
#pragma unroll 1
        for (int ci = 0; ci < G::NCH; ++ci) {
            tid = tid0; lane = lane0; asm volatile("" : "+v"(tid), "+v"(lane));
            r = lane & 31; h = lane >> 5; i16 = lane & 15; q4 = i16 >> 2; p4 = i16 & 3; g1 = (lane >> 4) & 1;
            uc8 = (tid % UPR) * 8; ui0 = tid / UPR; vi0 = tid >> 5; vc8 = (tid & 31) * 8; ei = tid >> 4; evc = (tid & 15) * 16;
#pragma unroll
            for (int jj = 0; jj < NU; ++jj) { const int i = ui0 + jj * (NTHR / UPR); float gl[8];
                if (!ODD) {
#pragma unroll
                    for (int e = 0; e < 4; ++e) { const float z0 = __uint_as_float(pz[jj][e] << 16), z1 = __uint_as_float(pz[jj][e] & 0xffff0000u);
                        gl[2 * e] = __logf(fmaxf(lb8[2 * e] + (1.f - lb8[2 * e]) * sigmoidf_(z0), 1e-30f)); gl[2 * e + 1] = __logf(fmaxf(lb8[2 * e + 1] + (1.f - lb8[2 * e + 1]) * sigmoidf_(z1), 1e-30f)); } }
                else { float rv[16];
#pragma unroll
                    for (int e = 0; e < 4; ++e) { rv[2 * e] = __uint_as_float(pr[0][e] << 16); rv[2 * e + 1] = __uint_as_float(pr[0][e] & 0xffff0000u); rv[8 + 2 * e] = __uint_as_float(pr[1][e] << 16); rv[8 + 2 * e + 1] = __uint_as_float(pr[1][e] & 0xffff0000u); }
                    const f32x4 bb0 = *(const LAS f32x4*)(lds + OFF_WUP + 16 * 512 + uc8 * 4), bb1 = *(const LAS f32x4*)(lds + OFF_WUP + 16 * 512 + uc8 * 4 + 16);
                    float pre[8] = {bb0[0], bb0[1], bb0[2], bb0[3], bb1[0], bb1[1], bb1[2], bb1[3]};
#pragma unroll
                    for (int rr = 0; rr < 16; ++rr) { const f32x4 w0 = *(const LAS f32x4*)(lds + OFF_WUP + rr * 512 + uc8 * 4), w1 = *(const LAS f32x4*)(lds + OFF_WUP + rr * 512 + uc8 * 4 + 16);
                        pre[0] += rv[rr] * w0[0]; pre[1] += rv[rr] * w0[1]; pre[2] += rv[rr] * w0[2]; pre[3] += rv[rr] * w0[3]; pre[4] += rv[rr] * w1[0]; pre[5] += rv[rr] * w1[1]; pre[6] += rv[rr] * w1[2]; pre[7] += rv[rr] * w1[3]; }
#pragma unroll
                    for (int e = 0; e < 8; ++e) gl[e] = (fminf(pre[e], 0.f) - __logf(1.f + __expf(-fabsf(pre[e])))) * (1.f / 16.f); }
                f32x4 o0 = {gl[0], gl[1], gl[2], gl[3]}, o1 = {gl[4], gl[5], gl[6], gl[7]};
                *(LAS f32x4*)(lds + G::OFF_B + i * G::RSB + uc8 * 4) = o0; *(LAS f32x4*)(lds + G::OFF_B + i * G::RSB + uc8 * 4 + 16) = o1; }
            __syncthreads();
            if (tid < 2 * G::KH) { const int c = tid % G::KH, i0 = (tid / G::KH) * 16; float acc = 0.f;
#pragma unroll
                for (int i = 0; i < 16; ++i) { LAS float* p = (LAS float*)(lds + G::OFF_B + (i0 + i) * G::RSB + c * 4); acc += *p; *p = acc; } }
            __syncthreads();
#pragma unroll
            for (int jj = 0; jj < NU; ++jj) { const int i = ui0 + jj * (NTHR / UPR);
                const f32x4 b0 = *(const LAS f32x4*)(lds + G::OFF_B + i * G::RSB + uc8 * 4), b1 = *(const LAS f32x4*)(lds + G::OFF_B + i * G::RSB + uc8 * 4 + 16);
                const f32x4 r0 = *(const LAS f32x4*)(lds + G::OFF_B + 15 * G::RSB + uc8 * 4), r1 = *(const LAS f32x4*)(lds + G::OFF_B + 15 * G::RSB + uc8 * 4 + 16);
                const f32x4 e0 = *(const LAS f32x4*)(lds + G::OFF_B + 31 * G::RSB + uc8 * 4), e1 = *(const LAS f32x4*)(lds + G::OFF_B + 31 * G::RSB + uc8 * 4 + 16);
                float rr[8] = {r0[0], r0[1], r0[2], r0[3], r1[0], r1[1], r1[2], r1[3]};
                float bb[8] = {b0[0], b0[1], b0[2], b0[3], b1[0], b1[1], b1[2], b1[3]}, ee[8] = {e0[0], e0[1], e0[2], e0[3], e1[0], e1[1], e1[2], e1[3]};
#pragma unroll
                for (int e = 0; e < 8; ++e) { if (i >= 16) bb[e] += rr[e]; ee[e] += rr[e]; }
                float kk[8], qq[8];
                if (!ODD) {
#pragma unroll
                    for (int e = 0; e < 4; ++e) { kk[2 * e] = (1.f - lb8[2 * e]) * (1.f - sigmoidf_(__uint_as_float(pz[jj][e] << 16))); kk[2 * e + 1] = (1.f - lb8[2 * e + 1]) * (1.f - sigmoidf_(__uint_as_float(pz[jj][e] & 0xffff0000u))); }
                    if (MODE) {
#pragma unroll
                        for (int e = 0; e < 4; ++e) { qq[2 * e] = siluf_(__uint_as_float(pq[jj][e] << 16)); qq[2 * e + 1] = siluf_(__uint_as_float(pq[jj][e] & 0xffff0000u)); } } }
                else {
#pragma unroll
                    for (int e = 0; e < 4; ++e) { kk[2 * e] = __uint_as_float(pz[jj][e] << 16); kk[2 * e + 1] = __uint_as_float(pz[jj][e] & 0xffff0000u); }
                    if (MODE) {
#pragma unroll
                        for (int e = 0; e < 4; ++e) { qq[2 * e] = __uint_as_float(pq[jj][e] << 16) * 0.08838834764831845f; qq[2 * e + 1] = __uint_as_float(pq[jj][e] & 0xffff0000u) * 0.08838834764831845f; } } }
                v4u w;
                w.x = cvtpk(kk[0] * __expf(ee[0] - bb[0]), kk[1] * __expf(ee[1] - bb[1])); w.y = cvtpk(kk[2] * __expf(ee[2] - bb[2]), kk[3] * __expf(ee[3] - bb[3]));
                w.z = cvtpk(kk[4] * __expf(ee[4] - bb[4]), kk[5] * __expf(ee[5] - bb[5])); w.w = cvtpk(kk[6] * __expf(ee[6] - bb[6]), kk[7] * __expf(ee[7] - bb[7]));
                *(LAS v4u*)(lds + G::OFF_W + i * G::RST + uc8 * 2) = w;
                if (i == 31) { f32x4 d0 = {__expf(ee[0]), __expf(ee[1]), __expf(ee[2]), __expf(ee[3])}, d1 = {__expf(ee[4]), __expf(ee[5]), __expf(ee[6]), __expf(ee[7])};
                    *(LAS f32x4*)(lds + G::OFF_D + uc8 * 4) = d0; *(LAS f32x4*)(lds + G::OFF_D + uc8 * 4 + 16) = d1;
#pragma unroll
                    for (int e = 0; e < 8; ++e) logd8[e] += ee[e]; }
                if (MODE) {
                    float dl[8];
#pragma unroll
                    for (int e = 0; e < 8; ++e) dl[e] = bb[e] - rr[e];
                    w.x = cvtpk(qq[0] * __expf(bb[0]), qq[1] * __expf(bb[1])); w.y = cvtpk(qq[2] * __expf(bb[2]), qq[3] * __expf(bb[3]));
                    w.z = cvtpk(qq[4] * __expf(bb[4]), qq[5] * __expf(bb[5])); w.w = cvtpk(qq[6] * __expf(bb[6]), qq[7] * __expf(bb[7]));
                    *(LAS v4u*)(lds + G::OFF_Q1 + i * G::RSK + uc8 * 2) = w;
                    w.x = cvtpk(qq[0] * expc(dl[0]), qq[1] * expc(dl[1])); w.y = cvtpk(qq[2] * expc(dl[2]), qq[3] * expc(dl[3]));
                    w.z = cvtpk(qq[4] * expc(dl[4]), qq[5] * expc(dl[5])); w.w = cvtpk(qq[6] * expc(dl[6]), qq[7] * expc(dl[7]));
                    *(LAS v4u*)(lds + G::OFF_Q2 + i * G::RSK + uc8 * 2) = w;
                    w.x = cvtpk(kk[0] * expc(-dl[0]), kk[1] * expc(-dl[1])); w.y = cvtpk(kk[2] * expc(-dl[2]), kk[3] * expc(-dl[3]));
                    w.z = cvtpk(kk[4] * expc(-dl[4]), kk[5] * expc(-dl[5])); w.w = cvtpk(kk[6] * expc(-dl[6]), kk[7] * expc(-dl[7]));
                    *(LAS v4u*)(lds + G::OFF_K2 + i * G::RSK + uc8 * 2) = w;
                }
            }
#pragma unroll
            for (int jj = 0; jj < 2; ++jj) *(LAS v4u*)(lds + G::OFF_V + (vi0 + 16 * jj) * G::RSV + vc8 * 2) = pv[jj];
            if (ci + 1 < G::NCH) SCAN_LOAD(ci + 1);
            __syncthreads();
            f32x16 o;
            if (MODE) {
#pragma unroll
                for (int e = 0; e < 16; ++e) o[e] = 0.f;
#pragma unroll
                for (int kt = 0; kt < 4; ++kt)
#pragma unroll
                    for (int st = 0; st < 2; ++st) { const LAS unsigned char* qp = lds + G::OFF_Q1 + r * G::RSK + (kc0 + 32 * kt + 16 * st + 4 * h) * 2;
                        const s16x4 lo = *(const LAS s16x4*)qp, hi = *(const LAS s16x4*)(qp + 16);
                        const bf16x8 a = __builtin_shufflevector(lo, hi, 0, 1, 2, 3, 4, 5, 6, 7);
                        o = SC_MFMA(a, pack8(S[kt], st), o); }
                f32x16 at;
#pragma unroll
                for (int e = 0; e < 16; ++e) at[e] = 0.f;
#pragma unroll
                for (int ks = 0; ks < 8; ++ks) { const bf16x8 a = *(const LAS bf16x8*)(lds + G::OFF_K2 + r * G::RSK + (kc0 + 16 * ks + 8 * h) * 2), bq = *(const LAS bf16x8*)(lds + G::OFF_Q2 + r * G::RSK + (kc0 + 16 * ks + 8 * h) * 2);
                    at = SC_MFMA(a, bq, at); }
#pragma unroll
                for (int e = 0; e < 16; ++e) { const int srow = (e & 3) + 8 * (e >> 2) + 4 * h; at[e] = (srow <= r) ? at[e] : 0.f; }
#pragma unroll
                for (int st = 0; st < 2; ++st) { const LAS unsigned char* vp = lds + G::OFF_V + (16 * st + 4 * h + q4) * G::RSV + (vcol0 + 16 * g1 + 4 * p4) * 2;
                    const s16x4 lo = trd(vp), hi = trd(vp + 8 * G::RSV);
                    const bf16x8 bv = __builtin_shufflevector(lo, hi, 0, 1, 2, 3, 4, 5, 6, 7);
                    o = SC_MFMA(pack8(at, st), bv, o); }
            }
#pragma unroll
            for (int kt = 0; kt < 4; ++kt)
#pragma unroll
                for (int g4 = 0; g4 < 4; ++g4) { const f32x4 dv = *(const LAS f32x4*)(lds + G::OFF_D + (kc0 + 32 * kt + 8 * g4 + 4 * h) * 4);
#pragma unroll
                    for (int e = 0; e < 4; ++e) S[kt][4 * g4 + e] *= dv[e]; }
#pragma unroll
            for (int st = 0; st < 2; ++st) { const LAS unsigned char* vp = lds + G::OFF_V + (16 * st + 8 * h + q4) * G::RSV + (vcol0 + 16 * g1 + 4 * p4) * 2;
                const s16x4 vlo = trd(vp), vhi = trd(vp + 4 * G::RSV);
                const bf16x8 bv = __builtin_shufflevector(vlo, vhi, 0, 1, 2, 3, 4, 5, 6, 7);
#pragma unroll
                for (int kt = 0; kt < 4; ++kt) { const LAS unsigned char* wp = lds + G::OFF_W + (16 * st + 8 * h + q4) * G::RST + (kc0 + 32 * kt + 16 * g1 + 4 * p4) * 2;
                    const s16x4 wlo = trd(wp), whi = trd(wp + 4 * G::RST);
                    const bf16x8 aw = __builtin_shufflevector(wlo, whi, 0, 1, 2, 3, 4, 5, 6, 7);
                    S[kt] = SC_MFMA(aw, bv, S[kt]); } }
            if (MODE) {
#pragma unroll
                for (int e = 0; e < 16; ++e) *(LAS float*)(lds + G::OFF_B + ((e & 3) + 8 * (e >> 2) + 4 * h) * G::RSO + (vcol0 + r) * 4) = o[e];
                __syncthreads();
                { const size_t m = (size_t)b * T + SCAN_TOK(ci, ei);
                  float v[16];
#pragma unroll
                  for (int e4 = 0; e4 < 4; ++e4) { const f32x4 x = *(const LAS f32x4*)(lds + G::OFF_B + ei * G::RSO + (evc + 4 * e4) * 4); v[4 * e4] = x[0]; v[4 * e4 + 1] = x[1]; v[4 * e4 + 2] = x[2]; v[4 * e4 + 3] = x[3]; }
                  if (dd == 0) { bf16* og = sp.OG + m * (G::NHG * 256) + hg * 256 + evc;
                      v4u w0, w1; w0.x = cvtpk(v[0], v[1]); w0.y = cvtpk(v[2], v[3]); w0.z = cvtpk(v[4], v[5]); w0.w = cvtpk(v[6], v[7]); w1.x = cvtpk(v[8], v[9]); w1.y = cvtpk(v[10], v[11]); w1.z = cvtpk(v[12], v[13]); w1.w = cvtpk(v[14], v[15]);
                      *(GAS v4u*)og = w0; *(GAS v4u*)(og + 8) = w1; }
                  else { float ss = 0.f;
#pragma unroll
                      for (int e = 0; e < 4; ++e) { v[2 * e] += __uint_as_float(pog[0][e] << 16); v[2 * e + 1] += __uint_as_float(pog[0][e] & 0xffff0000u); v[8 + 2 * e] += __uint_as_float(pog[1][e] << 16); v[8 + 2 * e + 1] += __uint_as_float(pog[1][e] & 0xffff0000u); }
#pragma unroll
                      for (int e = 0; e < 16; ++e) ss += v[e] * v[e];
#pragma unroll
                      for (int o_ = 1; o_ < G::DVH / 16; o_ <<= 1) ss += __shfl_xor(ss, o_);
                      const float rstd = 1.f / sqrtf(ss * (1.f / G::DVH) + EPS);
                      bf16* mp = sp.MIX + m * NMIX + G::GOFF + h0 * G::DVH + evc; const float* gwp = sp.gnw + li * (4 * G::DVH) + h0 * G::DVH + evc;
                      float gt[16];
#pragma unroll
                      for (int e = 0; e < 4; ++e) { gt[2 * e] = __uint_as_float(pgt[0][e] << 16); gt[2 * e + 1] = __uint_as_float(pgt[0][e] & 0xffff0000u); gt[8 + 2 * e] = __uint_as_float(pgt[1][e] << 16); gt[8 + 2 * e + 1] = __uint_as_float(pgt[1][e] & 0xffff0000u); }
#pragma unroll
                      for (int e4 = 0; e4 < 4; ++e4) { const f32x4 gw4 = *(const GAS f32x4*)(gwp + 4 * e4);
#pragma unroll
                          for (int e = 0; e < 4; ++e) v[4 * e4 + e] = v[4 * e4 + e] * rstd * gw4[e] * siluf_(gt[4 * e4 + e]); }
                      v4u w0o, w1o; w0o.x = cvtpk(v[0], v[1]); w0o.y = cvtpk(v[2], v[3]); w0o.z = cvtpk(v[4], v[5]); w0o.w = cvtpk(v[6], v[7]); w1o.x = cvtpk(v[8], v[9]); w1o.y = cvtpk(v[10], v[11]); w1o.z = cvtpk(v[12], v[13]); w1o.w = cvtpk(v[14], v[15]);
                      *(GAS v4u*)mp = w0o; *(GAS v4u*)(mp + 8) = w1o; }
                }
                if (ci + 1 < G::NCH) SCAN_LOAD_EPI(ci + 1);
            }
            __syncthreads();
        }
#undef SCAN_LOAD_EPI
#undef SCAN_LOAD
#undef SCAN_TOK
        if (!MODE) {
            bf16* Lp = sp.L + ((((size_t)(b * 4 + h0 + hh) * G::NSC + sc) * 2 + dir) * G::L_ITEM) + (size_t)((vcol0 - hh * G::DVH) + r) * 128;
#pragma unroll
            for (int kt = 0; kt < 4; ++kt)
#pragma unroll
                for (int g4 = 0; g4 < 4; ++g4) { v2u w; w.x = cvtpk(S[kt][4 * g4], S[kt][4 * g4 + 1]); w.y = cvtpk(S[kt][4 * g4 + 2], S[kt][4 * g4 + 3]); *(GAS v2u*)(Lp + 32 * kt + 8 * g4 + 4 * h) = w; }
            if (ui0 + (NU - 1) * (NTHR / UPR) == 31) {
                float* ld = sp.LOGD + (((size_t)(b * 4 + h0 + (uc8 >> 7)) * G::NSC + sc) * 2 + dir) * 128 + (uc8 & 127);
                f32x4 l0 = {logd8[0], logd8[1], logd8[2], logd8[3]}, l1 = {logd8[4], logd8[5], logd8[6], logd8[7]};
                *(GAS f32x4*)ld = l0; *(GAS f32x4*)(ld + 4) = l1; }
        }
        if (MODE) { asm volatile("s_waitcnt vmcnt(0)" ::: "memory"); __syncthreads(); }
    }
}

template <int ODD>
__device__ __forceinline__ void scan_combine(const Ctx& C, const ScanPtrs& sp) {
    typedef Geo<ODD> G;
    const int nunits = 16 * 2 * G::DVH * 16;
    for (int u = C.bid * NTHR + C.tid; u < nunits; u += C.G * NTHR) {
        const int k8 = (u & 15) * 8, j = (u >> 4) % G::DVH, dir = ((u >> 4) / G::DVH) & 1, bh = (u >> 4) / (G::DVH * 2);
        float S[8];
#pragma unroll
        for (int e = 0; e < 8; ++e) S[e] = 0.f;
#pragma unroll 4
        for (int s = 0; s < G::NSC; ++s) { const int sc = dir ? (G::NSC - 1 - s) : s;
            bf16* p = sp.L + (((size_t)bh * G::NSC + sc) * 2 + dir) * G::L_ITEM + (size_t)j * 128 + k8;
            const float* ld = sp.LOGD + (((size_t)bh * G::NSC + sc) * 2 + dir) * 128 + k8;
            const v4u w = *(const GAS v4u*)p; const f32x4 d0 = *(const GAS f32x4*)ld, d1 = *(const GAS f32x4*)(ld + 4);
            v4u o; o.x = cvtpk(S[0], S[1]); o.y = cvtpk(S[2], S[3]); o.z = cvtpk(S[4], S[5]); o.w = cvtpk(S[6], S[7]);
            *(GAS v4u*)p = o;
            const float dd[8] = {d0[0], d0[1], d0[2], d0[3], d1[0], d1[1], d1[2], d1[3]};
#pragma unroll
            for (int e = 0; e < 4; ++e) { S[2 * e] = __expf(dd[2 * e]) * S[2 * e] + __uint_as_float(w[e] << 16); S[2 * e + 1] = __expf(dd[2 * e + 1]) * S[2 * e + 1] + __uint_as_float(w[e] & 0xffff0000u); }
        }
    }
}
}

namespace attn {
using scan::bf16x8; using scan::s16x4; using scan::f32x16; using scan::cvtpk; using scan::trd; using scan::pack8;
constexpr int WK_RS = 144, WV_RS = 192, WK_OFF = 0, WV_OFF = 384 * WK_RS;
static_assert(WV_OFF + 384 * WV_RS <= RING_BYTES, "window attention LDS");
constexpr int MK_RS = 272, MV_RS = 520, MK_OFF = 0, MV_OFF = 256 * MK_RS;
static_assert(MV_OFF + 128 * MV_RS <= RING_BYTES + 8192, "memory attention LDS");

__device__ __forceinline__ void winattn_unit(const Ctx& C, const bf16* P, bf16* MIX, const float* sink8, int b, int n, int c) {
    const int tid = C.tid, wave = C.wave; int lane = C.lane; asm volatile("" : "+v"(lane));
    const int r = lane & 31, h = lane >> 5, i16 = lane & 15, q4 = i16 >> 2, p4 = i16 & 3, g1 = (lane >> 4) & 1;
    LAS unsigned char* lds = C.lds;
    for (int u = tid; u < 384 * 8; u += NTHR) { const int j = u >> 3, c8 = (u & 7) * 8, s = 128 * (c - 1) + j;
        v4u kv = {0u, 0u, 0u, 0u}, vv = {0u, 0u, 0u, 0u};
        if (s >= 0 && s < T) { const bf16* row = P + (size_t)(b * T + s) * NP_E; kv = *(const GAS v4u*)(row + E_KA + n * 64 + c8); vv = *(const GAS v4u*)(row + E_VA + n * 64 + c8); }
        *(LAS v4u*)(lds + WK_OFF + j * WK_RS + c8 * 2) = kv; *(LAS v4u*)(lds + WV_OFF + j * WV_RS + c8 * 2) = vv; }
    __syncthreads();
    const int hq = 4 * n + (wave >> 1);
    const float slope = exp2f(-(float)(hq + 1)), sk = sink8[hq];
#pragma unroll 1
    for (int tt = 0; tt < 2; ++tt) {
        const int qt = 2 * (wave & 1) + tt; const int t = 128 * c + 32 * qt + r; const size_t m = (size_t)b * T + t;
        bf16x8 qf[4];
#pragma unroll
        for (int ks = 0; ks < 4; ++ks) qf[ks] = *(const GAS bf16x8*)(P + m * NP_E + E_QA + hq * 64 + 16 * ks + 8 * h);
        f32x16 o[2];
#pragma unroll
        for (int dt = 0; dt < 2; ++dt)
#pragma unroll
            for (int e = 0; e < 16; ++e) o[dt][e] = 0.f;
        float mrun = sk, lrun = 0.f;
#pragma unroll 1
        for (int kg = 0; kg < 3; ++kg) {
            f32x16 st[3];
#pragma unroll
            for (int k3 = 0; k3 < 3; ++k3) {
#pragma unroll
                for (int e = 0; e < 16; ++e) st[k3][e] = 0.f;
#pragma unroll
                for (int ks = 0; ks < 4; ++ks) { const bf16x8 a = *(const LAS bf16x8*)(lds + WK_OFF + (32 * (qt + 3 * kg + k3) + r) * WK_RS + (16 * ks + 8 * h) * 2); st[k3] = SC_MFMA(a, qf[ks], st[k3]); } }
            float mx = -3e38f;
#pragma unroll
            for (int k3 = 0; k3 < 3; ++k3)
#pragma unroll
                for (int e = 0; e < 16; ++e) { const int kt = 3 * kg + k3; const int cr = (e & 3) + 8 * (e >> 2) + 4 * h; const int dd = 128 - 32 * kt + r - cr; const int s = 128 * (c - 1) + 32 * (qt + kt) + cr;
                    const int ad = dd < 0 ? -dd : dd; const bool valid = (ad <= 128) && (s >= 0) && (s < T);
                    const float val = valid ? (st[k3][e] * 0.125f - slope * (float)ad) : -3e38f; st[k3][e] = val; mx = fmaxf(mx, val); }
            mx = fmaxf(mx, __shfl_xor(mx, 32));
            const float mnew = fmaxf(mrun, mx), alpha = __expf(mrun - mnew);
            mrun = mnew; lrun *= alpha;
#pragma unroll
            for (int dt = 0; dt < 2; ++dt)
#pragma unroll
                for (int e = 0; e < 16; ++e) o[dt][e] *= alpha;
#pragma unroll
            for (int k3 = 0; k3 < 3; ++k3)
#pragma unroll
                for (int e = 0; e < 16; ++e) { const float p = (st[k3][e] > -1e38f) ? __expf(st[k3][e] - mnew) : 0.f; st[k3][e] = p; lrun += p; }
#pragma unroll
            for (int k3 = 0; k3 < 3; ++k3)
#pragma unroll
                for (int s2 = 0; s2 < 2; ++s2) { const bf16x8 bx = pack8(st[k3], s2);
#pragma unroll
                    for (int dt = 0; dt < 2; ++dt) { const LAS unsigned char* vp = lds + WV_OFF + (32 * (qt + 3 * kg + k3) + 16 * s2 + 4 * h + q4) * WV_RS + (32 * dt + 16 * g1 + 4 * p4) * 2;
                        const s16x4 lo = trd(vp), hi = trd(vp + 8 * WV_RS);
                        const bf16x8 a = __builtin_shufflevector(lo, hi, 0, 1, 2, 3, 4, 5, 6, 7);
                        o[dt] = SC_MFMA(a, bx, o[dt]); } }
        }
        const float inv = 1.f / (lrun + __shfl_xor(lrun, 32) + __expf(sk - mrun));
        bf16* mp = MIX + m * NMIX + X_GA + hq * 64;
#pragma unroll
        for (int dt = 0; dt < 2; ++dt)
#pragma unroll
            for (int g4 = 0; g4 < 4; ++g4) { const int d = 32 * dt + 8 * g4 + 4 * h; const v2u gv = *(const GAS v2u*)(mp + d);
                const float g0 = __uint_as_float(gv.x << 16), g1f = __uint_as_float(gv.x & 0xffff0000u), g2 = __uint_as_float(gv.y << 16), g3 = __uint_as_float(gv.y & 0xffff0000u);
                v2u w; w.x = cvtpk(o[dt][4 * g4] * inv * siluf_(g0), o[dt][4 * g4 + 1] * inv * siluf_(g1f)); w.y = cvtpk(o[dt][4 * g4 + 2] * inv * siluf_(g2), o[dt][4 * g4 + 3] * inv * siluf_(g3));
                *(GAS v2u*)(mp + d) = w; }
    }
    __syncthreads();
}

__device__ __forceinline__ void memattn_unit(const Ctx& C, const bf16* P, int NP, int QOFF, bf16* MIX, const bf16* MK, const bf16* MVT, int b, int hh, int tb) {
    const int tid = C.tid, wave = C.wave; int lane = C.lane; asm volatile("" : "+v"(lane));
    const int r = lane & 31, h = lane >> 5;
    LAS unsigned char* lds = C.lds;
    for (int u = tid; u < 256 * 16; u += NTHR) { const int j = u >> 4, c8 = (u & 15) * 8;
        *(LAS v4u*)(lds + MK_OFF + j * MK_RS + c8 * 2) = *(const GAS v4u*)(MK + (size_t)(b * NMEM + j) * 512 + hh * 128 + c8); }
    for (int u = tid; u < 128 * 32; u += NTHR) { const int d = u >> 5, c8 = (u & 31) * 8;
        const v4u w = *(const GAS v4u*)(MVT + (size_t)(hh * 128 + d) * 1024 + b * NMEM + c8);
        v2u w0 = {w.x, w.y}, w1 = {w.z, w.w};
        *(LAS v2u*)(lds + MV_OFF + d * MV_RS + c8 * 2) = w0; *(LAS v2u*)(lds + MV_OFF + d * MV_RS + c8 * 2 + 8) = w1; }
    __syncthreads();
    const size_t m = (size_t)b * T + tb * 256 + wave * 32 + r;
    f32x16 st[8];
    { bf16x8 qf[8];
#pragma unroll
      for (int ks = 0; ks < 8; ++ks) qf[ks] = *(const GAS bf16x8*)(P + m * NP + QOFF + hh * 128 + 16 * ks + 8 * h);
#pragma unroll
      for (int kt = 0; kt < 8; ++kt) {
#pragma unroll
          for (int e = 0; e < 16; ++e) st[kt][e] = 0.f;
#pragma unroll
          for (int ks = 0; ks < 8; ++ks) { const bf16x8 a = *(const LAS bf16x8*)(lds + MK_OFF + (32 * kt + r) * MK_RS + (16 * ks + 8 * h) * 2); st[kt] = SC_MFMA(a, qf[ks], st[kt]); } } }
    float mx = -3e38f;
#pragma unroll
    for (int kt = 0; kt < 8; ++kt)
#pragma unroll
        for (int e = 0; e < 16; ++e) mx = fmaxf(mx, st[kt][e]);
    mx = fmaxf(mx, __shfl_xor(mx, 32));
    float sum = 0.f;
#pragma unroll
    for (int kt = 0; kt < 8; ++kt)
#pragma unroll
        for (int e = 0; e < 16; ++e) { const float p = __expf((st[kt][e] - mx) * 0.08838834764831845f); st[kt][e] = p; sum += p; }
    sum += __shfl_xor(sum, 32);
    const float inv = 1.f / sum;
    f32x16 o[4];
#pragma unroll
    for (int dt = 0; dt < 4; ++dt)
#pragma unroll
        for (int e = 0; e < 16; ++e) o[dt][e] = 0.f;
#pragma unroll
    for (int kt = 0; kt < 8; ++kt)
#pragma unroll
        for (int s2 = 0; s2 < 2; ++s2) { const bf16x8 bx = pack8(st[kt], s2);
#pragma unroll
            for (int dt = 0; dt < 4; ++dt) { const LAS unsigned char* vp = lds + MV_OFF + (32 * dt + r) * MV_RS + (32 * kt + 16 * s2 + 4 * h) * 2;
                const s16x4 lo = *(const LAS s16x4*)vp, hi = *(const LAS s16x4*)(vp + 16);
                const bf16x8 a = __builtin_shufflevector(lo, hi, 0, 1, 2, 3, 4, 5, 6, 7);
                o[dt] = SC_MFMA(a, bx, o[dt]); } }
    bf16* mp = MIX + m * NMIX + X_GM + hh * 128;
#pragma unroll
    for (int dt = 0; dt < 4; ++dt)
#pragma unroll
        for (int g4 = 0; g4 < 4; ++g4) { const int d = 32 * dt + 8 * g4 + 4 * h; const v2u gv = *(const GAS v2u*)(mp + d);
            const float g0 = __uint_as_float(gv.x << 16), g1f = __uint_as_float(gv.x & 0xffff0000u), g2 = __uint_as_float(gv.y << 16), g3 = __uint_as_float(gv.y & 0xffff0000u);
            v2u w; w.x = cvtpk(o[dt][4 * g4] * inv * siluf_(g0), o[dt][4 * g4 + 1] * inv * siluf_(g1f)); w.y = cvtpk(o[dt][4 * g4 + 2] * inv * siluf_(g2), o[dt][4 * g4 + 3] * inv * siluf_(g3));
            *(GAS v2u*)(mp + d) = w; }
    __syncthreads();
}
}

constexpr int STEPS_PER_LAYER = 6, NSTEPS = 2 + DEPTH * STEPS_PER_LAYER;

__global__ void __launch_bounds__(NTHR, 2) mk_fwd(Args args) {
    extern __shared__ __attribute__((aligned(16))) unsigned char lds_raw[];
    Ctx C;
    C.lds = (LAS unsigned char*)lds_raw;
    C.tid = threadIdx.x; C.lane = C.tid & 63; C.wave = __builtin_amdgcn_readfirstlane(C.tid >> 6);
    C.G = gridDim.x; C.bid = blockIdx.x;
    C.out = args.out; C.ws = args.ws;
    volatile LAS unsigned* MISC = (volatile LAS unsigned*)(C.lds + MISC_OFF);
    for (int u = C.tid; u < (LDS_BYTES - RING_BYTES) / 4; u += NTHR) ((LAS unsigned*)(C.lds + RING_BYTES))[u] = 0u;
    __syncthreads();
    XcdBarrier bar; bar.bar = (unsigned*)(C.ws + WS_CTL) + CW_BAR; bar.x = 0; bar.st = nullptr;
    const int lo = args.ph_lo, hi = args.ph_hi;
    if (hi - lo > 1) bar = xcd_barrier_post((unsigned*)(C.ws + WS_CTL) + CW_BAR, MISC + 8);
    int step = 0; bool run_ = false;
#define PHASE_BEGIN { int _st = step; asm volatile("" : "+s"(_st)); run_ = (_st >= lo && _st < hi); } if (run_) { { unsigned char* _w = args.ws; float* _o = args.out; asm volatile("" : "+s"(_w), "+s"(_o)); C.ws = _w; C.out = _o; \
        int _t = threadIdx.x; asm volatile("" : "+v"(_t)); C.tid = _t; C.lane = _t & 63; C.wave = __builtin_amdgcn_readfirstlane(_t >> 6); \
        gw = C.bid * NWAVES + C.wave; wscr = (LAS float*)(C.lds + C.wave * 16384); \
        P = (bf16*)(C.ws + WS_P); MIX = (bf16*)(C.ws + WS_MIX); HN = (bf16*)(C.ws + WS_HN); }
#define PHASE_END   if (step + 1 < hi) xcd_barrier(bar); } ++step;

    int gw = C.bid * NWAVES + C.wave; const int NGW = C.G * NWAVES;
    LAS float* wscr = (LAS float*)(C.lds + C.wave * 16384);
    bf16* P = (bf16*)(C.ws + WS_P); bf16* MIX = (bf16*)(C.ws + WS_MIX); bf16* HN = (bf16*)(C.ws + WS_HN);

    PHASE_BEGIN if (TEST_MASK & 1) phase_prep(C, args); PHASE_END
    PHASE_BEGIN
#pragma unroll 1
        for (int l = 0; l < DEPTH; ++l) {
            const bf16* WKV = (const bf16*)(C.ws + WS_WKV) + (size_t)l * 1024 * 1024; const bf16* MEMN = (const bf16*)(C.ws + WS_MEMN);
#if USE_PG8
            { pg8::Gemm g{MEMN, WKV, 1024, 512, 1024}; pg8::StaticOrder S; S.init(1024, 512, C.G, (C.bid + C.G - 16 * l) % C.G);
              pg8::EpiProj e{(bf16*)(C.ws + WS_MEMK) + (size_t)l * 1024 * 512, nullptr, 512, 1 << 20};
              pg8::gemm_phase<pg8::EpiProj, pg8::StaticOrder, false, true>(C.lds, g, S, e); }
            { pg8::Gemm g{WKV + (size_t)512 * 1024, MEMN, 512, 1024, 1024}; pg8::StaticOrder S; S.init(512, 1024, C.G, (C.bid + C.G - 16 * l - 8) % C.G);
              pg8::EpiProj e{(bf16*)(C.ws + WS_MEMVT) + (size_t)l * 512 * 1024, nullptr, 1024, 1 << 20};
              pg8::gemm_phase<pg8::EpiProj, pg8::StaticOrder, false, true>(C.lds, g, S, e); }
#else
            EpiStoreBf16 ek{(bf16*)(C.ws + WS_MEMK) + (size_t)l * 1024 * 512, 512};
            gemm_naive(C, MEMN, 1024, WKV, 1024, 1024, 512, 1024, (C.bid + 32 * l) % C.G, C.G, ek);
            EpiStoreBf16 ev{(bf16*)(C.ws + WS_MEMVT) + (size_t)l * 512 * 1024, 1024};
            gemm_naive(C, WKV + (size_t)512 * 1024, 1024, MEMN, 1024, 512, 1024, 1024, (C.bid + 32 * l + 128) % C.G, C.G, ev);
#endif
        }
    PHASE_END

#pragma unroll 1
    for (int l = 0; l < DEPTH; ++l) {
        const int odd = l & 1, li = l >> 1;
        PHASE_BEGIN
#if USE_PG8
            pg8::Gemm g{HN, (const bf16*)(C.ws + WS_WIN), M, odd ? NIN_O : NIN_E, 1024}; pg8::StaticOrder S; S.init(M, odd ? NIN_O : NIN_E, C.G, C.bid);
            pg8::EpiProj e{P, MIX, odd ? NP_O : NP_E, (odd ? NP_O : NP_E) / 256};
            pg8::gemm_phase<pg8::EpiProj, pg8::StaticOrder, true, true>(C.lds, g, S, e);
#else
            EpiInProj e{P, MIX, odd ? NP_O : NP_E};
            gemm_naive(C, HN, 1024, (const bf16*)(C.ws + WS_WIN), 1024, M, odd ? NIN_O : NIN_E, 1024, C.bid, C.G, e);
#endif
        PHASE_END
        PHASE_BEGIN
#if USE_MFMA_SCAN
            { scan::ScanPtrs sp{P, MIX, (bf16*)(C.ws + (odd ? WS_L_O : WS_L_E)), (float*)(C.ws + WS_LOGD), (bf16*)(C.ws + (odd ? WS_OG_O : WS_OG_E)), args.in[5], args.in[10], args.in[11], odd ? args.in[12] : args.in[6]};
              const int NHG = odd ? 4 : 2, NSC = odd ? 16 : 32;
              for (int it = C.bid; it < BATCH * NHG * NSC * 2; it += C.G) { const int dir = it & 1, sc = (it >> 1) % NSC, hg = ((it >> 1) / NSC) % NHG, b = (it >> 1) / (NSC * NHG);
                  if (odd) scan::scan_item2<1, 0>(C, sp, li, b, hg, sc, dir); else scan::scan_item2<0, 0>(C, sp, li, b, hg, sc, dir); } }
            const int nscan = 0;
#if USE_MFMA_ATTN
            if (!odd) for (int it = C.bid; it < BATCH * 2 * 32; it += C.G) { const int c = it & 31, n = (it >> 5) & 1, b = it >> 6; attn::winattn_unit(C, P, MIX, args.in[4] + li * 8, b, n, c); }
            for (int it = C.bid; it < BATCH * 4 * 16; it += C.G) { const int tb = it & 15, hh = (it >> 4) & 3, b = it >> 6;
                attn::memattn_unit(C, P, odd ? NP_O : NP_E, odd ? O_QM : E_QM, MIX, (const bf16*)(C.ws + WS_MEMK) + (size_t)l * 1024 * 512, (const bf16*)(C.ws + WS_MEMVT) + (size_t)l * 512 * 1024, b, hh, tb); }
#endif
#else
            const int nscan = odd ? 128 : 64;
#endif
            if (gw < nscan) { if (TEST_MASK & 4) { if (odd) naive_scan_item<1>(C, args.in[5], args.in[10], args.in[11], l, gw, wscr); else naive_scan_item<0>(C, args.in[5], args.in[10], args.in[11], l, gw, wscr); } }
            else {
                const int w2 = gw - nscan, NW2 = NGW - nscan;
                const int nA = (odd || USE_MFMA_ATTN) ? 0 : M * 8, nM = USE_MFMA_ATTN ? 0 : M * 4, nW = (l + 1 < DEPTH) ? win_items(l + 1) : 0;
                for (int it = w2; it < nA + nM + nW; it += NW2) {
                    if (it < nA) naive_winattn_item(C, args.in[4] + li * 8, it, wscr);
                    else if (it < nA + nM) naive_memattn_item(C, l, it - nA, wscr);
                    else win_item(C, args.in[3], args.in[9], l + 1, it - nA - nM, wscr);
                }
            }
        PHASE_END
        PHASE_BEGIN
#if USE_MFMA_SCAN
            { scan::ScanPtrs sp{P, MIX, (bf16*)(C.ws + (odd ? WS_L_O : WS_L_E)), (float*)(C.ws + WS_LOGD), (bf16*)(C.ws + (odd ? WS_OG_O : WS_OG_E)), args.in[5], args.in[10], args.in[11], odd ? args.in[12] : args.in[6]};
              if (odd) scan::scan_combine<1>(C, sp); else scan::scan_combine<0>(C, sp); }
#else
            for (int it = gw; it < M * 4; it += NGW) { if (odd) naive_gnorm_item<1>(C, args.in[12], l, it); else naive_gnorm_item<0>(C, args.in[6], l, it); }
#endif
        PHASE_END
        PHASE_BEGIN
#if USE_MFMA_SCAN
            { scan::ScanPtrs sp{P, MIX, (bf16*)(C.ws + (odd ? WS_L_O : WS_L_E)), (float*)(C.ws + WS_LOGD), (bf16*)(C.ws + (odd ? WS_OG_O : WS_OG_E)), args.in[5], args.in[10], args.in[11], odd ? args.in[12] : args.in[6]};
              const int NHG = odd ? 4 : 2, NSC = odd ? 16 : 32;
              for (int it = C.bid; it < BATCH * NHG * NSC; it += C.G) { const int sc = it % NSC, hg = (it / NSC) % NHG, b = it / (NSC * NHG);
                  if (odd) scan::scan_item2<1, 1>(C, sp, li, b, hg, sc, 0); else scan::scan_item2<0, 1>(C, sp, li, b, hg, sc, 0); } }
#endif
        PHASE_END
        PHASE_BEGIN
#if USE_PG8
            pg8::Gemm g{MIX, (const bf16*)(C.ws + WS_WOUT) + (size_t)l * 1024 * 1536, M, 1024, 1536}; pg8::StaticOrder S; S.init(M, 1024, C.G, C.bid);
            pg8::EpiResidF32 e{l == 0 ? args.in[0] : C.out, C.out};
            pg8::gemm_phase<pg8::EpiResidF32, pg8::StaticOrder, false, true>(C.lds, g, S, e);
#else
            EpiResid e{l == 0 ? args.in[0] : C.out, C.out};
            gemm_naive(C, MIX, NMIX, (const bf16*)(C.ws + WS_WOUT) + (size_t)l * 1024 * 1536, 1536, M, 1024, 1536, C.bid, C.G, e);
#endif
        PHASE_END
        PHASE_BEGIN
            if (!(TEST_MASK & 32)) {} else if (l + 1 < DEPTH) { const float* g = ((l + 1) & 1) ? args.in[8] + ((l + 1) >> 1) * D : args.in[2] + ((l + 1) >> 1) * D;
                for (int r = gw; r < M; r += NGW) rms_row_to_bf16(C.out + (size_t)r * D, g, HN + (size_t)r * D, C.lane); }
            else { for (int r = gw; r < M; r += NGW) rms_row_to_f32(C.out + (size_t)r * D, args.in[16], C.out + (size_t)r * D, C.lane); }
        PHASE_END
    }
#undef PHASE_BEGIN
#undef PHASE_END
}

extern "C" void kernel_launch(void* const* d_in, const int* in_sizes, int n_in, void* d_out, int out_size, void* d_ws, size_t ws_size, hipStream_t stream) {
    static int grid = 0;
    if (grid == 0) {
        if (n_in != 17 || out_size != M * D || ws_size < WS_END) { fprintf(stderr, "kernel_launch: unexpected shapes n_in %d out %d ws %zu\n", n_in, out_size, ws_size); grid = -1; return; }
        int dev = 0, cus = 0, per_cu = 0;
        if (hipGetDevice(&dev) != hipSuccess || hipDeviceGetAttribute(&cus, hipDeviceAttributeMultiprocessorCount, dev) != hipSuccess) { grid = -1; return; }
        if (hipFuncSetAttribute((const void*)mk_fwd, hipFuncAttributeMaxDynamicSharedMemorySize, LDS_BYTES) != hipSuccess) { fprintf(stderr, "kernel_launch: hipFuncSetAttribute failed\n"); grid = -1; return; }
        if (hipOccupancyMaxActiveBlocksPerMultiprocessor(&per_cu, (const void*)mk_fwd, NTHR, LDS_BYTES) != hipSuccess || per_cu < 1)
            fprintf(stderr, "kernel_launch: occupancy query reports %d blocks per CU\n", per_cu);
        (void)hipGetLastError();
        grid = cus;
    }
    if (grid < 0) return;
    if (hipMemsetAsync((char*)d_ws + WS_CTL, 0, CTL_ZERO_BYTES, stream) != hipSuccess) return;
    Args a{};
    for (int i = 0; i < 17; ++i) a.in[i] = (const float*)d_in[i];
    a.out = (float*)d_out; a.ws = (unsigned char*)d_ws;
#if MK_ONE_LAUNCH
    a.ph_lo = 0; a.ph_hi = NSTEPS;
    hipLaunchKernelGGL(mk_fwd, dim3(grid), dim3(NTHR), LDS_BYTES, stream, a);
#else
    for (int s = 0; s < NSTEPS; ++s) { a.ph_lo = s; a.ph_hi = s + 1; hipLaunchKernelGGL(mk_fwd, dim3(grid), dim3(NTHR), LDS_BYTES, stream, a); }
#endif
}
```

Before: 2.059 ms.

## Add software-pipelined chunkwise scan kernel and restructure memory cross-attention loads

Introduces scan_item3, a new version of the chunkwise HGRN2/GLA scan that prefetches gate, key/query/value and epilogue operands one to two chunks ahead into registers. It also splits the gate staging into separate compute and prefix-sum stages so global loads overlap with MFMA work, and it enlarges the LDS ring to hold the extra buffers. Memory cross-attention now loads Q early and batches its K/V global loads into registers before the LDS stores. It also processes the output in two halves, with gate values prefetched per half. Sigmoid/SiLU and the softmax normalisation use the hardware reciprocal. The cost is more registers and LDS, which may lower occupancy and adds some precision risk.

```diff
diff --git a/kernel.hip b/kernel.hip
--- a/kernel.hip
+++ b/kernel.hip
@@ -71,8 +71,8 @@
     for (int o = 1; o < 64; o <<= 1) v = fmaxf(v, __shfl_xor(v, o));
     return v;
 }
-__device__ __forceinline__ float sigmoidf_(float z) { return 1.f / (1.f + __expf(-z)); }
-__device__ __forceinline__ float siluf_(float z) { return z / (1.f + __expf(-z)); }
+__device__ __forceinline__ float sigmoidf_(float z) { return __builtin_amdgcn_rcpf(1.f + __expf(-z)); }
+__device__ __forceinline__ float siluf_(float z) { return z * __builtin_amdgcn_rcpf(1.f + __expf(-z)); }
 
 #define XB_TMO      128
 #define XB_XCNT(j)  (256  + 64 * (j))
@@ -135,9 +135,9 @@
     __syncthreads();
 }
 
-constexpr int RING_BYTES = 139264;
+constexpr int RING_BYTES = 157696;
 constexpr int MISC_OFF = RING_BYTES + 320;
-constexpr int LDS_BYTES = 147456;
+constexpr int LDS_BYTES = 161792;
 
 struct Args { const float* in[17]; float* out; unsigned char* ws; int ph_lo, ph_hi; };
 static_assert(sizeof(Args) == 17 * 8 + 8 + 8 + 8, "Args has no padding");
@@ -1047,6 +1047,232 @@
     }
 }
 
+template <int ODD, int MODE>
+__device__ __forceinline__ void scan_item3(const Ctx& C, const ScanPtrs& sp, int li, int b, int hg, int sc, int dir0) {
+    typedef Geo<ODD> G;
+    constexpr int NU = G::KH / 128, UPR = G::KH / 8, RPU = NTHR / UPR;
+    constexpr int OFF_B = 0, OFF_O = 32768, OFF_Q1 = OFF_O + 32 * G::RSO, OFF_Q2 = OFF_Q1 + 32 * G::RSK, OFF_K2 = OFF_Q2 + 32 * G::RSK, OFF_W = OFF_K2 + 32 * G::RSK,
+                  OFF_V = OFF_W + 32 * G::RST, OFF_D = OFF_V + 32 * G::RSV, OFF_ER = OFF_D + 1024, OFF_EBR = OFF_ER + 1024, OFF_WUP = OFF_EBR + 1024, OFF_END3 = OFF_WUP + (ODD ? 16 * 512 + 512 : 1024);
+    static_assert(OFF_END3 <= RING_BYTES, "scan v3 LDS map");
+    const int tid0 = C.tid, wave = C.wave; int lane0 = C.lane; asm volatile("" : "+v"(lane0));
+    int tid = tid0, lane = lane0; int r = lane & 31, h = lane >> 5, i16 = lane & 15, q4 = i16 >> 2, p4 = i16 & 3, g1 = (lane >> 4) & 1;
+    const int hh = wave / (8 / G::NH), h0 = hg * G::NH;
+    const int kc0 = hh * 128, vcol0 = wave * 32;
+    LAS unsigned char* lds = C.lds;
+    const int sc0 = sc * G::SCLEN;
+    const bf16* Pb = sp.P + (size_t)b * T * G::NP;
+    int uc8 = (tid % UPR) * 8, ui0 = tid / UPR, vi0 = tid >> 5, vc8 = (tid & 31) * 8, ei = tid >> 4, evc = (tid & 15) * 16;
+    f32x16 S[4];
+    for (int dd = 0; dd < (MODE ? 2 : 1); ++dd) {
+        const int dir = MODE ? dd : dir0;
+        float logd8[8];
+#pragma unroll
+        for (int e = 0; e < 8; ++e) logd8[e] = 0.f;
+        if (!ODD) { if (tid < G::KH) { const int ch = h0 * 128 + tid; float lbv = 0.f;
+                if (li == 1) lbv = 1.f / (1.f + __expf(sp.lbp[(0 * 2 + dir) * 512 + ch] - sp.lbp[(1 * 2 + dir) * 512 + ch]));
+                *(LAS float*)(lds + OFF_WUP + tid * 4) = lbv; } }
+        else {
+            for (int u = tid; u < 16 * 128; u += NTHR) *(LAS float*)(lds + OFF_WUP + u * 4) = sp.wgu[((size_t)(li * 2 + dir) * 16 + (u >> 7)) * 512 + h0 * 128 + (u & 127)];
+            if (tid < 128) *(LAS float*)(lds + OFF_WUP + 16 * 512 + tid * 4) = sp.bgp[(li * 2 + dir) * 512 + h0 * 128 + tid];
+        }
+        v4u pg[NU][ODD ? 2 : 1];
+        v4u pk[NU], pq[NU], pv[2], pog[2] = {{0u, 0u, 0u, 0u}, {0u, 0u, 0u, 0u}}, pgt[2] = {{0u, 0u, 0u, 0u}, {0u, 0u, 0u, 0u}};
+#define S3_TOK(ci_, i_) (dir ? (sc0 + G::SCLEN - 1 - 32 * (ci_) - (i_)) : (sc0 + 32 * (ci_) + (i_)))
+#define S3_LOAD_G(ci_) do { _Pragma("unroll") for (int jj = 0; jj < NU; ++jj) { const bf16* row = Pb + (size_t)S3_TOK(ci_, ui0 + jj * RPU) * G::NP; \
+            if (!ODD) pg[jj][0] = *(const GAS v4u*)(row + (dir ? E_ZB : E_ZF) + h0 * 128 + uc8); \
+            else { pg[jj][0] = *(const GAS v4u*)(row + (dir ? O_RB : O_RF)); pg[jj][ODD ? 1 : 0] = *(const GAS v4u*)(row + (dir ? O_RB : O_RF) + 8); } } } while (0)
+#define S3_LOAD_M(ci_) do { _Pragma("unroll") for (int jj = 0; jj < NU; ++jj) { const bf16* row = Pb + (size_t)S3_TOK(ci_, ui0 + jj * RPU) * G::NP; \
+            if (ODD) pk[jj] = *(const GAS v4u*)(row + O_KC + h0 * 128 + uc8); \
+            if (MODE) pq[jj] = *(const GAS v4u*)(row + G::QOFF + h0 * 128 + uc8); } \
+            _Pragma("unroll") for (int jj = 0; jj < 2; ++jj) pv[jj] = *(const GAS v4u*)(Pb + (size_t)S3_TOK(ci_, vi0 + 16 * jj) * G::NP + G::VOFF + h0 * G::DVH + vc8); } while (0)
+#define S3_LOAD_E(ci_) do { if (MODE && dd == 1) { const size_t m_ = (size_t)b * T + S3_TOK(ci_, ei); const bf16* og_ = sp.OG + m_ * (G::NHG * 256) + hg * 256 + evc; const bf16* mp_ = sp.MIX + m_ * NMIX + G::GOFF + h0 * G::DVH + evc; \
+            pog[0] = *(const GAS v4u*)og_; pog[1] = *(const GAS v4u*)(og_ + 8); pgt[0] = *(const GAS v4u*)mp_; pgt[1] = *(const GAS v4u*)(mp_ + 8); } } while (0)
+#define S3_STAGE_A() do { _Pragma("unroll") for (int jj = 0; jj < NU; ++jj) { const int i = ui0 + jj * RPU; float gl[8]; \
+            if (!ODD) { const f32x4 l0_ = *(const LAS f32x4*)(lds + OFF_WUP + uc8 * 4), l1_ = *(const LAS f32x4*)(lds + OFF_WUP + uc8 * 4 + 16); const float lb8[8] = {l0_[0], l0_[1], l0_[2], l0_[3], l1_[0], l1_[1], l1_[2], l1_[3]}; \
+                _Pragma("unroll") for (int e = 0; e < 4; ++e) { const float s0 = sigmoidf_(__uint_as_float(pg[jj][0][e] << 16)), s1 = sigmoidf_(__uint_as_float(pg[jj][0][e] & 0xffff0000u)); \
+                    gl[2 * e] = __logf(fmaxf(lb8[2 * e] + (1.f - lb8[2 * e]) * s0, 1e-30f)); gl[2 * e + 1] = __logf(fmaxf(lb8[2 * e + 1] + (1.f - lb8[2 * e + 1]) * s1, 1e-30f)); \
+                    } } \
+            else { float rv[16]; \
+                _Pragma("unroll") for (int e = 0; e < 4; ++e) { rv[2 * e] = __uint_as_float(pg[jj][0][e] << 16); rv[2 * e + 1] = __uint_as_float(pg[jj][0][e] & 0xffff0000u); rv[8 + 2 * e] = __uint_as_float(pg[jj][ODD ? 1 : 0][e] << 16); rv[8 + 2 * e + 1] = __uint_as_float(pg[jj][ODD ? 1 : 0][e] & 0xffff0000u); } \
+                const f32x4 bb0 = *(const LAS f32x4*)(lds + OFF_WUP + 16 * 512 + uc8 * 4), bb1 = *(const LAS f32x4*)(lds + OFF_WUP + 16 * 512 + uc8 * 4 + 16); \
+                float pre[8] = {bb0[0], bb0[1], bb0[2], bb0[3], bb1[0], bb1[1], bb1[2], bb1[3]}; \
+                _Pragma("unroll") for (int rr = 0; rr < 16; ++rr) { const f32x4 w0 = *(const LAS f32x4*)(lds + OFF_WUP + rr * 512 + uc8 * 4), w1 = *(const LAS f32x4*)(lds + OFF_WUP + rr * 512 + uc8 * 4 + 16); \
+                    pre[0] += rv[rr] * w0[0]; pre[1] += rv[rr] * w0[1]; pre[2] += rv[rr] * w0[2]; pre[3] += rv[rr] * w0[3]; pre[4] += rv[rr] * w1[0]; pre[5] += rv[rr] * w1[1]; pre[6] += rv[rr] * w1[2]; pre[7] += rv[rr] * w1[3]; } \
+                _Pragma("unroll") for (int e = 0; e < 8; ++e) gl[e] = (fminf(pre[e], 0.f) - __logf(1.f + __expf(-fabsf(pre[e])))) * (1.f / 16.f); } \
+            f32x4 o0 = {gl[0], gl[1], gl[2], gl[3]}, o1 = {gl[4], gl[5], gl[6], gl[7]}; \
+            *(LAS f32x4*)(lds + OFF_B + i * G::RSB + uc8 * 4) = o0; *(LAS f32x4*)(lds + OFF_B + i * G::RSB + uc8 * 4 + 16) = o1; } } while (0)
+#define S3_STAGE_B() do { if (tid < 2 * G::KH) { const int c = tid % G::KH, i0 = (tid / G::KH) * 16; float gv[16]; \
+            _Pragma("unroll") for (int i = 0; i < 16; ++i) gv[i] = *(const LAS float*)(lds + OFF_B + (i0 + i) * G::RSB + c * 4); \
+            _Pragma("unroll") for (int i = 1; i < 16; ++i) gv[i] += gv[i - 1]; \
+            _Pragma("unroll") for (int i = 0; i < 16; ++i) *(LAS float*)(lds + OFF_B + (i0 + i) * G::RSB + c * 4) = gv[i]; \
+            *(LAS float*)(lds + (i0 ? OFF_EBR : OFF_ER) + c * 4) = __expf(gv[15]); } } while (0)
+        if (MODE) { const bf16* Lp = sp.L + ((((size_t)(b * 4 + h0 + hh) * G::NSC + sc) * 2 + dir) * G::L_ITEM) + (size_t)((vcol0 - hh * G::DVH) + r) * 128;
+#pragma unroll
+            for (int kt = 0; kt < 4; ++kt)
+#pragma unroll
+                for (int g4 = 0; g4 < 4; ++g4) { const v2u w = *(const GAS v2u*)(Lp + 32 * kt + 8 * g4 + 4 * h);
+                    S[kt][4 * g4 + 0] = __uint_as_float(w.x << 16); S[kt][4 * g4 + 1] = __uint_as_float(w.x & 0xffff0000u); S[kt][4 * g4 + 2] = __uint_as_float(w.y << 16); S[kt][4 * g4 + 3] = __uint_as_float(w.y & 0xffff0000u); } }
+        else {
+#pragma unroll
+            for (int kt = 0; kt < 4; ++kt)
+#pragma unroll
+                for (int e = 0; e < 16; ++e) S[kt][e] = 0.f; }
+        S3_LOAD_G(0); S3_LOAD_M(0); S3_LOAD_E(0);
+        __syncthreads();
+        S3_STAGE_A();
+        S3_LOAD_G(1);
+        __syncthreads();
+        S3_STAGE_B();
+        __syncthreads();
+#pragma unroll 1
+        for (int ci = 0; ci < G::NCH; ++ci) {
+            tid = tid0; lane = lane0; asm volatile("" : "+v"(tid), "+v"(lane));
+            r = lane & 31; h = lane >> 5; i16 = lane & 15; q4 = i16 >> 2; p4 = i16 & 3; g1 = (lane >> 4) & 1;
+            uc8 = (tid % UPR) * 8; ui0 = tid / UPR; vi0 = tid >> 5; vc8 = (tid & 31) * 8; ei = tid >> 4; evc = (tid & 15) * 16;
+#pragma unroll
+            for (int jj = 0; jj < NU; ++jj) { const int i = ui0 + jj * RPU;
+                const f32x4 b0 = *(const LAS f32x4*)(lds + OFF_B + i * G::RSB + uc8 * 4), b1 = *(const LAS f32x4*)(lds + OFF_B + i * G::RSB + uc8 * 4 + 16);
+                const f32x4 r0 = *(const LAS f32x4*)(lds + OFF_B + 15 * G::RSB + uc8 * 4), r1 = *(const LAS f32x4*)(lds + OFF_B + 15 * G::RSB + uc8 * 4 + 16);
+                const f32x4 er0 = *(const LAS f32x4*)(lds + OFF_ER + uc8 * 4), er1 = *(const LAS f32x4*)(lds + OFF_ER + uc8 * 4 + 16);
+                const f32x4 eb0 = *(const LAS f32x4*)(lds + OFF_EBR + uc8 * 4), eb1 = *(const LAS f32x4*)(lds + OFF_EBR + uc8 * 4 + 16);
+                const float rr[8] = {r0[0], r0[1], r0[2], r0[3], r1[0], r1[1], r1[2], r1[3]}, bl[8] = {b0[0], b0[1], b0[2], b0[3], b1[0], b1[1], b1[2], b1[3]};
+                const float er[8] = {er0[0], er0[1], er0[2], er0[3], er1[0], er1[1], er1[2], er1[3]}, ebr[8] = {eb0[0], eb0[1], eb0[2], eb0[3], eb1[0], eb1[1], eb1[2], eb1[3]};
+                float dl[8];
+#pragma unroll
+                for (int e = 0; e < 8; ++e) dl[e] = (i >= 16) ? bl[e] : bl[e] - rr[e];
+                float qq[8], kx[8];
+                if (ODD) {
+#pragma unroll
+                    for (int e = 0; e < 4; ++e) { kx[2 * e] = __uint_as_float(pk[jj][e] << 16); kx[2 * e + 1] = __uint_as_float(pk[jj][e] & 0xffff0000u); } }
+                else { f32x4 p0 = {0.f, 0.f, 0.f, 0.f}, p1 = {0.f, 0.f, 0.f, 0.f};
+                    if ((i & 15) != 0) { p0 = *(const LAS f32x4*)(lds + OFF_B + (i - 1) * G::RSB + uc8 * 4); p1 = *(const LAS f32x4*)(lds + OFF_B + (i - 1) * G::RSB + uc8 * 4 + 16); }
+                    const float pb[8] = {p0[0], p0[1], p0[2], p0[3], p1[0], p1[1], p1[2], p1[3]};
+#pragma unroll
+                    for (int e = 0; e < 8; ++e) kx[e] = 1.f - __expf(bl[e] - pb[e]); }
+                if (MODE) {
+#pragma unroll
+                    for (int e = 0; e < 4; ++e) { const float q0 = __uint_as_float(pq[jj][e] << 16), q1 = __uint_as_float(pq[jj][e] & 0xffff0000u);
+                        qq[2 * e] = ODD ? q0 * 0.08838834764831845f : siluf_(q0); qq[2 * e + 1] = ODD ? q1 * 0.08838834764831845f : siluf_(q1); } }
+                float k2[8], q2[8];
+#pragma unroll
+                for (int e = 0; e < 8; ++e) { const float e1 = __expf(fminf(fmaxf(dl[e], -80.f), 80.f)); k2[e] = kx[e] * __builtin_amdgcn_rcpf(e1); if (MODE) q2[e] = qq[e] * e1; }
+                v4u w;
+                w.x = cvtpk(k2[0] * ebr[0], k2[1] * ebr[1]); w.y = cvtpk(k2[2] * ebr[2], k2[3] * ebr[3]); w.z = cvtpk(k2[4] * ebr[4], k2[5] * ebr[5]); w.w = cvtpk(k2[6] * ebr[6], k2[7] * ebr[7]);
+                *(LAS v4u*)(lds + OFF_W + i * G::RST + uc8 * 2) = w;
+                if (i == 31) { f32x4 d0 = {er[0] * ebr[0], er[1] * ebr[1], er[2] * ebr[2], er[3] * ebr[3]}, d1 = {er[4] * ebr[4], er[5] * ebr[5], er[6] * ebr[6], er[7] * ebr[7]};
+                    *(LAS f32x4*)(lds + OFF_D + uc8 * 4) = d0; *(LAS f32x4*)(lds + OFF_D + uc8 * 4 + 16) = d1;
+#pragma unroll
+                    for (int e = 0; e < 8; ++e) logd8[e] += bl[e] + rr[e]; }
+                if (MODE) {
+                    w.x = cvtpk(q2[0] * er[0], q2[1] * er[1]); w.y = cvtpk(q2[2] * er[2], q2[3] * er[3]); w.z = cvtpk(q2[4] * er[4], q2[5] * er[5]); w.w = cvtpk(q2[6] * er[6], q2[7] * er[7]);
+                    *(LAS v4u*)(lds + OFF_Q1 + i * G::RSK + uc8 * 2) = w;
+                    w.x = cvtpk(q2[0], q2[1]); w.y = cvtpk(q2[2], q2[3]); w.z = cvtpk(q2[4], q2[5]); w.w = cvtpk(q2[6], q2[7]);
+                    *(LAS v4u*)(lds + OFF_Q2 + i * G::RSK + uc8 * 2) = w;
+                    w.x = cvtpk(k2[0], k2[1]); w.y = cvtpk(k2[2], k2[3]); w.z = cvtpk(k2[4], k2[5]); w.w = cvtpk(k2[6], k2[7]);
+                    *(LAS v4u*)(lds + OFF_K2 + i * G::RSK + uc8 * 2) = w;
+                }
+            }
+#pragma unroll
+            for (int jj = 0; jj < 2; ++jj) *(LAS v4u*)(lds + OFF_V + (vi0 + 16 * jj) * G::RSV + vc8 * 2) = pv[jj];
+            { const int cn1 = (ci + 1 < G::NCH) ? ci + 1 : G::NCH - 1; S3_LOAD_M(cn1); }
+            __syncthreads();
+            f32x16 o;
+            if (MODE) {
+#pragma unroll
+                for (int e = 0; e < 16; ++e) o[e] = 0.f;
+#pragma unroll
+                for (int kt = 0; kt < 4; ++kt)
+#pragma unroll
+                    for (int st = 0; st < 2; ++st) { const LAS unsigned char* qp = lds + OFF_Q1 + r * G::RSK + (kc0 + 32 * kt + 16 * st + 4 * h) * 2;
+                        const s16x4 lo = *(const LAS s16x4*)qp, hi = *(const LAS s16x4*)(qp + 16);
+                        const bf16x8 a = __builtin_shufflevector(lo, hi, 0, 1, 2, 3, 4, 5, 6, 7);
+                        o = SC_MFMA(a, pack8(S[kt], st), o); }
+                f32x16 at;
+#pragma unroll
+                for (int e = 0; e < 16; ++e) at[e] = 0.f;
+#pragma unroll
+                for (int ks = 0; ks < 8; ++ks) { const bf16x8 a = *(const LAS bf16x8*)(lds + OFF_K2 + r * G::RSK + (kc0 + 16 * ks + 8 * h) * 2), bq = *(const LAS bf16x8*)(lds + OFF_Q2 + r * G::RSK + (kc0 + 16 * ks + 8 * h) * 2);
+                    at = SC_MFMA(a, bq, at); }
+#pragma unroll
+                for (int e = 0; e < 16; ++e) { const int srow = (e & 3) + 8 * (e >> 2) + 4 * h; at[e] = (srow <= r) ? at[e] : 0.f; }
+#pragma unroll
+                for (int st = 0; st < 2; ++st) { const LAS unsigned char* vp = lds + OFF_V + (16 * st + 4 * h + q4) * G::RSV + (vcol0 + 16 * g1 + 4 * p4) * 2;
+                    const s16x4 lo = trd(vp), hi = trd(vp + 8 * G::RSV);
+                    const bf16x8 bv = __builtin_shufflevector(lo, hi, 0, 1, 2, 3, 4, 5, 6, 7);
+                    o = SC_MFMA(pack8(at, st), bv, o); }
+            }
+#pragma unroll
+            for (int kt = 0; kt < 4; ++kt)
+#pragma unroll
+                for (int g4 = 0; g4 < 4; ++g4) { const f32x4 dv = *(const LAS f32x4*)(lds + OFF_D + (kc0 + 32 * kt + 8 * g4 + 4 * h) * 4);
+#pragma unroll
+                    for (int e = 0; e < 4; ++e) S[kt][4 * g4 + e] *= dv[e]; }
+#pragma unroll
+            for (int st = 0; st < 2; ++st) { const LAS unsigned char* vp = lds + OFF_V + (16 * st + 8 * h + q4) * G::RSV + (vcol0 + 16 * g1 + 4 * p4) * 2;
+                const s16x4 vlo = trd(vp), vhi = trd(vp + 4 * G::RSV);
+                const bf16x8 bv = __builtin_shufflevector(vlo, vhi, 0, 1, 2, 3, 4, 5, 6, 7);
+#pragma unroll
+                for (int kt = 0; kt < 4; ++kt) { const LAS unsigned char* wp = lds + OFF_W + (16 * st + 8 * h + q4) * G::RST + (kc0 + 32 * kt + 16 * g1 + 4 * p4) * 2;
+                    const s16x4 wlo = trd(wp), whi = trd(wp + 4 * G::RST);
+                    const bf16x8 aw = __builtin_shufflevector(wlo, whi, 0, 1, 2, 3, 4, 5, 6, 7);
+                    S[kt] = SC_MFMA(aw, bv, S[kt]); } }
+            if (MODE) {
+#pragma unroll
+                for (int e = 0; e < 16; ++e) *(LAS float*)(lds + OFF_O + ((e & 3) + 8 * (e >> 2) + 4 * h) * G::RSO + (vcol0 + r) * 4) = o[e]; }
+            { S3_STAGE_A(); const int cn2 = (ci + 2 < G::NCH) ? ci + 2 : G::NCH - 1; S3_LOAD_G(cn2); }
+            __syncthreads();
+            S3_STAGE_B();
+            if (MODE) {
+                const size_t m = (size_t)b * T + S3_TOK(ci, ei);
+                float v[16];
+#pragma unroll
+                for (int e4 = 0; e4 < 4; ++e4) { const f32x4 x = *(const LAS f32x4*)(lds + OFF_O + ei * G::RSO + (evc + 4 * e4) * 4); v[4 * e4] = x[0]; v[4 * e4 + 1] = x[1]; v[4 * e4 + 2] = x[2]; v[4 * e4 + 3] = x[3]; }
+                if (dd == 0) { bf16* og = sp.OG + m * (G::NHG * 256) + hg * 256 + evc;
+                    v4u w0, w1; w0.x = cvtpk(v[0], v[1]); w0.y = cvtpk(v[2], v[3]); w0.z = cvtpk(v[4], v[5]); w0.w = cvtpk(v[6], v[7]); w1.x = cvtpk(v[8], v[9]); w1.y = cvtpk(v[10], v[11]); w1.z = cvtpk(v[12], v[13]); w1.w = cvtpk(v[14], v[15]);
+                    *(GAS v4u*)og = w0; *(GAS v4u*)(og + 8) = w1; }
+                else { float ss = 0.f;
+#pragma unroll
+                    for (int e = 0; e < 4; ++e) { v[2 * e] += __uint_as_float(pog[0][e] << 16); v[2 * e + 1] += __uint_as_float(pog[0][e] & 0xffff0000u); v[8 + 2 * e] += __uint_as_float(pog[1][e] << 16); v[8 + 2 * e + 1] += __uint_as_float(pog[1][e] & 0xffff0000u); }
+#pragma unroll
+                    for (int e = 0; e < 16; ++e) ss += v[e] * v[e];
+#pragma unroll
+                    for (int o_ = 1; o_ < G::DVH / 16; o_ <<= 1) ss += __shfl_xor(ss, o_);
+                    const float rstd = 1.f / sqrtf(ss * (1.f / G::DVH) + EPS);
+                    bf16* mp = sp.MIX + m * NMIX + G::GOFF + h0 * G::DVH + evc; const float* gwp = sp.gnw + li * (4 * G::DVH) + h0 * G::DVH + evc;
+                    float gt[16];
+#pragma unroll
+                    for (int e = 0; e < 4; ++e) { gt[2 * e] = __uint_as_float(pgt[0][e] << 16); gt[2 * e + 1] = __uint_as_float(pgt[0][e] & 0xffff0000u); gt[8 + 2 * e] = __uint_as_float(pgt[1][e] << 16); gt[8 + 2 * e + 1] = __uint_as_float(pgt[1][e] & 0xffff0000u); }
+#pragma unroll
+                    for (int e4 = 0; e4 < 4; ++e4) { const f32x4 gw4 = *(const GAS f32x4*)(gwp + 4 * e4);
+#pragma unroll
+                        for (int e = 0; e < 4; ++e) v[4 * e4 + e] = v[4 * e4 + e] * rstd * gw4[e] * siluf_(gt[4 * e4 + e]); }
+                    v4u w0o, w1o; w0o.x = cvtpk(v[0], v[1]); w0o.y = cvtpk(v[2], v[3]); w0o.z = cvtpk(v[4], v[5]); w0o.w = cvtpk(v[6], v[7]); w1o.x = cvtpk(v[8], v[9]); w1o.y = cvtpk(v[10], v[11]); w1o.z = cvtpk(v[12], v[13]); w1o.w = cvtpk(v[14], v[15]);
+                    *(GAS v4u*)mp = w0o; *(GAS v4u*)(mp + 8) = w1o; }
+                { const int cn1 = (ci + 1 < G::NCH) ? ci + 1 : G::NCH - 1; S3_LOAD_E(cn1); }
+            }
+            __syncthreads();
+        }
+#undef S3_STAGE_B
+#undef S3_STAGE_A
+#undef S3_LOAD_E
+#undef S3_LOAD_M
+#undef S3_LOAD_G
+#undef S3_TOK
+        if (!MODE) {
+            bf16* Lp = sp.L + ((((size_t)(b * 4 + h0 + hh) * G::NSC + sc) * 2 + dir) * G::L_ITEM) + (size_t)((vcol0 - hh * G::DVH) + r) * 128;
+#pragma unroll
+            for (int kt = 0; kt < 4; ++kt)
+#pragma unroll
+                for (int g4 = 0; g4 < 4; ++g4) { v2u w; w.x = cvtpk(S[kt][4 * g4], S[kt][4 * g4 + 1]); w.y = cvtpk(S[kt][4 * g4 + 2], S[kt][4 * g4 + 3]); *(GAS v2u*)(Lp + 32 * kt + 8 * g4 + 4 * h) = w; }
+            if (ui0 + (NU - 1) * RPU == 31) {
+                float* ld = sp.LOGD + (((size_t)(b * 4 + h0 + (uc8 >> 7)) * G::NSC + sc) * 2 + dir) * 128 + (uc8 & 127);
+                f32x4 l0 = {logd8[0], logd8[1], logd8[2], logd8[3]}, l1 = {logd8[4], logd8[5], logd8[6], logd8[7]};
+                *(GAS f32x4*)ld = l0; *(GAS f32x4*)(ld + 4) = l1; }
+        }
+        if (MODE) { asm volatile("s_waitcnt vmcnt(0)" ::: "memory"); __syncthreads(); }
+    }
+}
+
 template <int ODD>
 __device__ __forceinline__ void scan_combine(const Ctx& C, const ScanPtrs& sp) {
     typedef Geo<ODD> G;
@@ -1082,25 +1308,38 @@
     const int tid = C.tid, wave = C.wave; int lane = C.lane; asm volatile("" : "+v"(lane));
     const int r = lane & 31, h = lane >> 5, i16 = lane & 15, q4 = i16 >> 2, p4 = i16 & 3, g1 = (lane >> 4) & 1;
     LAS unsigned char* lds = C.lds;
-    for (int u = tid; u < 384 * 8; u += NTHR) { const int j = u >> 3, c8 = (u & 7) * 8, s = 128 * (c - 1) + j;
-        v4u kv = {0u, 0u, 0u, 0u}, vv = {0u, 0u, 0u, 0u};
-        if (s >= 0 && s < T) { const bf16* row = P + (size_t)(b * T + s) * NP_E; kv = *(const GAS v4u*)(row + E_KA + n * 64 + c8); vv = *(const GAS v4u*)(row + E_VA + n * 64 + c8); }
-        *(LAS v4u*)(lds + WK_OFF + j * WK_RS + c8 * 2) = kv; *(LAS v4u*)(lds + WV_OFF + j * WV_RS + c8 * 2) = vv; }
+    const int hq = 4 * n + (wave >> 1);
+    bf16x8 qf[2][4];
+#pragma unroll
+    for (int tt = 0; tt < 2; ++tt)
+#pragma unroll
+        for (int ks = 0; ks < 4; ++ks) qf[tt][ks] = *(const GAS bf16x8*)(P + ((size_t)b * T + 128 * c + 32 * (2 * (wave & 1) + tt) + r) * NP_E + E_QA + hq * 64 + 16 * ks + 8 * h);
+    { v4u kv[6], vv[6];
+#pragma unroll
+      for (int it = 0; it < 6; ++it) { const int u = tid + it * NTHR, j = u >> 3, c8 = (u & 7) * 8, s = 128 * (c - 1) + j, sc_ = s < 0 ? 0 : (s >= T ? T - 1 : s);
+          const bf16* row = P + (size_t)(b * T + sc_) * NP_E; kv[it] = *(const GAS v4u*)(row + E_KA + n * 64 + c8); vv[it] = *(const GAS v4u*)(row + E_VA + n * 64 + c8); }
+#pragma unroll
+      for (int it = 0; it < 6; ++it) { const int u = tid + it * NTHR, j = u >> 3, c8 = (u & 7) * 8, s = 128 * (c - 1) + j; const bool ok = (s >= 0) && (s < T); const v4u z = {0u, 0u, 0u, 0u};
+          *(LAS v4u*)(lds + WK_OFF + j * WK_RS + c8 * 2) = ok ? kv[it] : z; *(LAS v4u*)(lds + WV_OFF + j * WV_RS + c8 * 2) = ok ? vv[it] : z; } }
     __syncthreads();
-    const int hq = 4 * n + (wave >> 1);
     const float slope = exp2f(-(float)(hq + 1)), sk = sink8[hq];
-#pragma unroll 1
+    const bool edge = (c == 0) || (c == T / 128 - 1);
+#pragma unroll
     for (int tt = 0; tt < 2; ++tt) {
         const int qt = 2 * (wave & 1) + tt; const int t = 128 * c + 32 * qt + r; const size_t m = (size_t)b * T + t;
-        bf16x8 qf[4];
-#pragma unroll
-        for (int ks = 0; ks < 4; ++ks) qf[ks] = *(const GAS bf16x8*)(P + m * NP_E + E_QA + hq * 64 + 16 * ks + 8 * h);
+        bf16* mp = MIX + m * NMIX + X_GA + hq * 64;
+        v2u gv[2][4];
+#pragma unroll
+        for (int dt = 0; dt < 2; ++dt)
+#pragma unroll
+            for (int g4 = 0; g4 < 4; ++g4) gv[dt][g4] = *(const GAS v2u*)(mp + 32 * dt + 8 * g4 + 4 * h);
         f32x16 o[2];
 #pragma unroll
         for (int dt = 0; dt < 2; ++dt)
 #pragma unroll
             for (int e = 0; e < 16; ++e) o[dt][e] = 0.f;
         float mrun = sk, lrun = 0.f;
+        const float basef = (float)(128 + r - 4 * h);
 #pragma unroll 1
         for (int kg = 0; kg < 3; ++kg) {
             f32x16 st[3];
@@ -1109,14 +1348,16 @@
 #pragma unroll
                 for (int e = 0; e < 16; ++e) st[k3][e] = 0.f;
 #pragma unroll
-                for (int ks = 0; ks < 4; ++ks) { const bf16x8 a = *(const LAS bf16x8*)(lds + WK_OFF + (32 * (qt + 3 * kg + k3) + r) * WK_RS + (16 * ks + 8 * h) * 2); st[k3] = SC_MFMA(a, qf[ks], st[k3]); } }
+                for (int ks = 0; ks < 4; ++ks) { const bf16x8 a = *(const LAS bf16x8*)(lds + WK_OFF + (32 * (qt + 3 * kg + k3) + r) * WK_RS + (16 * ks + 8 * h) * 2); st[k3] = SC_MFMA(a, qf[tt][ks], st[k3]); } }
             float mx = -3e38f;
+            const float kgf = basef - 96.f * (float)kg;
 #pragma unroll
             for (int k3 = 0; k3 < 3; ++k3)
 #pragma unroll
-                for (int e = 0; e < 16; ++e) { const int kt = 3 * kg + k3; const int cr = (e & 3) + 8 * (e >> 2) + 4 * h; const int dd = 128 - 32 * kt + r - cr; const int s = 128 * (c - 1) + 32 * (qt + kt) + cr;
-                    const int ad = dd < 0 ? -dd : dd; const bool valid = (ad <= 128) && (s >= 0) && (s < T);
-                    const float val = valid ? (st[k3][e] * 0.125f - slope * (float)ad) : -3e38f; st[k3][e] = val; mx = fmaxf(mx, val); }
+                for (int e = 0; e < 16; ++e) { const float dist = fabsf(kgf - (float)(32 * k3 + (e & 3) + 8 * (e >> 2)));
+                    bool valid = dist <= 128.f;
+                    if (edge) { const int s = 128 * (c - 1) + 32 * (qt + 3 * kg + k3) + (e & 3) + 8 * (e >> 2) + 4 * h; valid = valid && (s >= 0) && (s < T); }
+                    const float val = valid ? (st[k3][e] * 0.125f - slope * dist) : -3e38f; st[k3][e] = val; mx = fmaxf(mx, val); }
             mx = fmaxf(mx, __shfl_xor(mx, 32));
             const float mnew = fmaxf(mrun, mx), alpha = __expf(mrun - mnew);
             mrun = mnew; lrun *= alpha;
@@ -1127,7 +1368,7 @@
 #pragma unroll
             for (int k3 = 0; k3 < 3; ++k3)
 #pragma unroll
-                for (int e = 0; e < 16; ++e) { const float p = (st[k3][e] > -1e38f) ? __expf(st[k3][e] - mnew) : 0.f; st[k3][e] = p; lrun += p; }
+                for (int e = 0; e < 16; ++e) { const float p = __expf(st[k3][e] - mnew); st[k3][e] = p; lrun += p; }
 #pragma unroll
             for (int k3 = 0; k3 < 3; ++k3)
 #pragma unroll
@@ -1138,13 +1379,12 @@
                         const bf16x8 a = __builtin_shufflevector(lo, hi, 0, 1, 2, 3, 4, 5, 6, 7);
                         o[dt] = SC_MFMA(a, bx, o[dt]); } }
         }
-        const float inv = 1.f / (lrun + __shfl_xor(lrun, 32) + __expf(sk - mrun));
-        bf16* mp = MIX + m * NMIX + X_GA + hq * 64;
+        const float inv = __builtin_amdgcn_rcpf(lrun + __shfl_xor(lrun, 32) + __expf(sk - mrun));
 #pragma unroll
         for (int dt = 0; dt < 2; ++dt)
 #pragma unroll
-            for (int g4 = 0; g4 < 4; ++g4) { const int d = 32 * dt + 8 * g4 + 4 * h; const v2u gv = *(const GAS v2u*)(mp + d);
-                const float g0 = __uint_as_float(gv.x << 16), g1f = __uint_as_float(gv.x & 0xffff0000u), g2 = __uint_as_float(gv.y << 16), g3 = __uint_as_float(gv.y & 0xffff0000u);
+            for (int g4 = 0; g4 < 4; ++g4) { const int d = 32 * dt + 8 * g4 + 4 * h; const v2u g = gv[dt][g4];
+                const float g0 = __uint_as_float(g.x << 16), g1f = __uint_as_float(g.x & 0xffff0000u), g2 = __uint_as_float(g.y << 16), g3 = __uint_as_float(g.y & 0xffff0000u);
                 v2u w; w.x = cvtpk(o[dt][4 * g4] * inv * siluf_(g0), o[dt][4 * g4 + 1] * inv * siluf_(g1f)); w.y = cvtpk(o[dt][4 * g4 + 2] * inv * siluf_(g2), o[dt][4 * g4 + 3] * inv * siluf_(g3));
                 *(GAS v2u*)(mp + d) = w; }
     }
@@ -1155,24 +1395,27 @@
     const int tid = C.tid, wave = C.wave; int lane = C.lane; asm volatile("" : "+v"(lane));
     const int r = lane & 31, h = lane >> 5;
     LAS unsigned char* lds = C.lds;
-    for (int u = tid; u < 256 * 16; u += NTHR) { const int j = u >> 4, c8 = (u & 15) * 8;
-        *(LAS v4u*)(lds + MK_OFF + j * MK_RS + c8 * 2) = *(const GAS v4u*)(MK + (size_t)(b * NMEM + j) * 512 + hh * 128 + c8); }
-    for (int u = tid; u < 128 * 32; u += NTHR) { const int d = u >> 5, c8 = (u & 31) * 8;
-        const v4u w = *(const GAS v4u*)(MVT + (size_t)(hh * 128 + d) * 1024 + b * NMEM + c8);
-        v2u w0 = {w.x, w.y}, w1 = {w.z, w.w};
-        *(LAS v2u*)(lds + MV_OFF + d * MV_RS + c8 * 2) = w0; *(LAS v2u*)(lds + MV_OFF + d * MV_RS + c8 * 2 + 8) = w1; }
+    const size_t m = (size_t)b * T + tb * 256 + wave * 32 + r;
+    bf16x8 qf[8];
+#pragma unroll
+    for (int ks = 0; ks < 8; ++ks) qf[ks] = *(const GAS bf16x8*)(P + m * NP + QOFF + hh * 128 + 16 * ks + 8 * h);
+    { v4u kv[8], vv[8];
+#pragma unroll
+      for (int it = 0; it < 8; ++it) { const int u = tid + it * NTHR; kv[it] = *(const GAS v4u*)(MK + (size_t)(b * NMEM + (u >> 4)) * 512 + hh * 128 + (u & 15) * 8);
+          vv[it] = *(const GAS v4u*)(MVT + (size_t)(hh * 128 + (u >> 5)) * 1024 + b * NMEM + (u & 31) * 8); }
+#pragma unroll
+      for (int it = 0; it < 8; ++it) { const int u = tid + it * NTHR; *(LAS v4u*)(lds + MK_OFF + (u >> 4) * MK_RS + (u & 15) * 16) = kv[it];
+          v2u w0 = {vv[it].x, vv[it].y}, w1 = {vv[it].z, vv[it].w};
+          *(LAS v2u*)(lds + MV_OFF + (u >> 5) * MV_RS + (u & 31) * 16) = w0; *(LAS v2u*)(lds + MV_OFF + (u >> 5) * MV_RS + (u & 31) * 16 + 8) = w1; } }
     __syncthreads();
-    const size_t m = (size_t)b * T + tb * 256 + wave * 32 + r;
     f32x16 st[8];
-    { bf16x8 qf[8];
-#pragma unroll
-      for (int ks = 0; ks < 8; ++ks) qf[ks] = *(const GAS bf16x8*)(P + m * NP + QOFF + hh * 128 + 16 * ks + 8 * h);
-#pragma unroll
-      for (int kt = 0; kt < 8; ++kt) {
-#pragma unroll
-          for (int e = 0; e < 16; ++e) st[kt][e] = 0.f;
-#pragma unroll
-          for (int ks = 0; ks < 8; ++ks) { const bf16x8 a = *(const LAS bf16x8*)(lds + MK_OFF + (32 * kt + r) * MK_RS + (16 * ks + 8 * h) * 2); st[kt] = SC_MFMA(a, qf[ks], st[kt]); } } }
+#pragma unroll
+    for (int kt = 0; kt < 8; ++kt) {
+#pragma unroll
+        for (int e = 0; e < 16; ++e) st[kt][e] = 0.f;
+#pragma unroll
+        for (int ks = 0; ks < 8; ++ks) { const bf16x8 a = *(const LAS bf16x8*)(lds + MK_OFF + (32 * kt + r) * MK_RS + (16 * ks + 8 * h) * 2); st[kt] = SC_MFMA(a, qf[ks], st[kt]); } }
+    bf16* mp = MIX + m * NMIX + X_GM + hh * 128;
     float mx = -3e38f;
 #pragma unroll
     for (int kt = 0; kt < 8; ++kt)
@@ -1180,34 +1423,43 @@
         for (int e = 0; e < 16; ++e) mx = fmaxf(mx, st[kt][e]);
     mx = fmaxf(mx, __shfl_xor(mx, 32));
     float sum = 0.f;
-#pragma unroll
-    for (int kt = 0; kt < 8; ++kt)
+    bf16x8 pf[8][2];
+#pragma unroll
+    for (int kt = 0; kt < 8; ++kt) {
 #pragma unroll
         for (int e = 0; e < 16; ++e) { const float p = __expf((st[kt][e] - mx) * 0.08838834764831845f); st[kt][e] = p; sum += p; }
+        pf[kt][0] = pack8(st[kt], 0); pf[kt][1] = pack8(st[kt], 1); }
     sum += __shfl_xor(sum, 32);
-    const float inv = 1.f / sum;
-    f32x16 o[4];
-#pragma unroll
-    for (int dt = 0; dt < 4; ++dt)
-#pragma unroll
-        for (int e = 0; e < 16; ++e) o[dt][e] = 0.f;
-#pragma unroll
-    for (int kt = 0; kt < 8; ++kt)
-#pragma unroll
-        for (int s2 = 0; s2 < 2; ++s2) { const bf16x8 bx = pack8(st[kt], s2);
-#pragma unroll
-            for (int dt = 0; dt < 4; ++dt) { const LAS unsigned char* vp = lds + MV_OFF + (32 * dt + r) * MV_RS + (32 * kt + 16 * s2 + 4 * h) * 2;
-                const s16x4 lo = *(const LAS s16x4*)vp, hi = *(const LAS s16x4*)(vp + 16);
-                const bf16x8 a = __builtin_shufflevector(lo, hi, 0, 1, 2, 3, 4, 5, 6, 7);
-                o[dt] = SC_MFMA(a, bx, o[dt]); } }
-    bf16* mp = MIX + m * NMIX + X_GM + hh * 128;
-#pragma unroll
-    for (int dt = 0; dt < 4; ++dt)
-#pragma unroll
-        for (int g4 = 0; g4 < 4; ++g4) { const int d = 32 * dt + 8 * g4 + 4 * h; const v2u gv = *(const GAS v2u*)(mp + d);
-            const float g0 = __uint_as_float(gv.x << 16), g1f = __uint_as_float(gv.x & 0xffff0000u), g2 = __uint_as_float(gv.y << 16), g3 = __uint_as_float(gv.y & 0xffff0000u);
-            v2u w; w.x = cvtpk(o[dt][4 * g4] * inv * siluf_(g0), o[dt][4 * g4 + 1] * inv * siluf_(g1f)); w.y = cvtpk(o[dt][4 * g4 + 2] * inv * siluf_(g2), o[dt][4 * g4 + 3] * inv * siluf_(g3));
-            *(GAS v2u*)(mp + d) = w; }
+    const float inv = __builtin_amdgcn_rcpf(sum);
+#pragma unroll
+    for (int dh = 0; dh < 2; ++dh) {
+        v2u gv[2][4];
+#pragma unroll
+        for (int d2 = 0; d2 < 2; ++d2)
+#pragma unroll
+            for (int g4 = 0; g4 < 4; ++g4) gv[d2][g4] = *(const GAS v2u*)(mp + 32 * (2 * dh + d2) + 8 * g4 + 4 * h);
+        f32x16 o[2];
+#pragma unroll
+        for (int d2 = 0; d2 < 2; ++d2)
+#pragma unroll
+            for (int e = 0; e < 16; ++e) o[d2][e] = 0.f;
+#pragma unroll
+        for (int kt = 0; kt < 8; ++kt)
+#pragma unroll
+            for (int s2 = 0; s2 < 2; ++s2)
+#pragma unroll
+                for (int d2 = 0; d2 < 2; ++d2) { const LAS unsigned char* vp = lds + MV_OFF + (32 * (2 * dh + d2) + r) * MV_RS + (32 * kt + 16 * s2 + 4 * h) * 2;
+                    const s16x4 lo = *(const LAS s16x4*)vp, hi = *(const LAS s16x4*)(vp + 16);
+                    const bf16x8 a = __builtin_shufflevector(lo, hi, 0, 1, 2, 3, 4, 5, 6, 7);
+                    o[d2] = SC_MFMA(a, pf[kt][s2], o[d2]); }
+#pragma unroll
+        for (int d2 = 0; d2 < 2; ++d2)
+#pragma unroll
+            for (int g4 = 0; g4 < 4; ++g4) { const int d = 32 * (2 * dh + d2) + 8 * g4 + 4 * h; const v2u g = gv[d2][g4];
+                const float g0 = __uint_as_float(g.x << 16), g1f = __uint_as_float(g.x & 0xffff0000u), g2 = __uint_as_float(g.y << 16), g3 = __uint_as_float(g.y & 0xffff0000u);
+                v2u w; w.x = cvtpk(o[d2][4 * g4] * inv * siluf_(g0), o[d2][4 * g4 + 1] * inv * siluf_(g1f)); w.y = cvtpk(o[d2][4 * g4 + 2] * inv * siluf_(g2), o[d2][4 * g4 + 3] * inv * siluf_(g3));
+                *(GAS v2u*)(mp + d) = w; }
+    }
     __syncthreads();
 }
 }
@@ -1277,7 +1529,7 @@
             { scan::ScanPtrs sp{P, MIX, (bf16*)(C.ws + (odd ? WS_L_O : WS_L_E)), (float*)(C.ws + WS_LOGD), (bf16*)(C.ws + (odd ? WS_OG_O : WS_OG_E)), args.in[5], args.in[10], args.in[11], odd ? args.in[12] : args.in[6]};
               const int NHG = odd ? 4 : 2, NSC = odd ? 16 : 32;
               for (int it = C.bid; it < BATCH * NHG * NSC * 2; it += C.G) { const int dir = it & 1, sc = (it >> 1) % NSC, hg = ((it >> 1) / NSC) % NHG, b = (it >> 1) / (NSC * NHG);
-                  if (odd) scan::scan_item2<1, 0>(C, sp, li, b, hg, sc, dir); else scan::scan_item2<0, 0>(C, sp, li, b, hg, sc, dir); } }
+                  if (odd) scan::scan_item3<1, 0>(C, sp, li, b, hg, sc, dir); else scan::scan_item3<0, 0>(C, sp, li, b, hg, sc, dir); } }
             const int nscan = 0;
 #if USE_MFMA_ATTN
             if (!odd) for (int it = C.bid; it < BATCH * 2 * 32; it += C.G) { const int c = it & 31, n = (it >> 5) & 1, b = it >> 6; attn::winattn_unit(C, P, MIX, args.in[4] + li * 8, b, n, c); }
@@ -1311,7 +1563,7 @@
             { scan::ScanPtrs sp{P, MIX, (bf16*)(C.ws + (odd ? WS_L_O : WS_L_E)), (float*)(C.ws + WS_LOGD), (bf16*)(C.ws + (odd ? WS_OG_O : WS_OG_E)), args.in[5], args.in[10], args.in[11], odd ? args.in[12] : args.in[6]};
               const int NHG = odd ? 4 : 2, NSC = odd ? 16 : 32;
               for (int it = C.bid; it < BATCH * NHG * NSC; it += C.G) { const int sc = it % NSC, hg = (it / NSC) % NHG, b = it / (NSC * NHG);
-                  if (odd) scan::scan_item2<1, 1>(C, sp, li, b, hg, sc, 0); else scan::scan_item2<0, 1>(C, sp, li, b, hg, sc, 0); } }
+                  if (odd) scan::scan_item3<1, 1>(C, sp, li, b, hg, sc, 0); else scan::scan_item3<0, 1>(C, sp, li, b, hg, sc, 0); } }
 #endif
         PHASE_END
         PHASE_BEGIN
```

Measured after the change: 1.997 ms. -3.0%, faster.
